# Kernel optimization log

Measured on AMD Instinct MI355X. Metric: run time of the kernel, lower is better.

## Reference

```python
"""Hybrid decoder block: forgetting attention (FoX) and differential attention run as parallel
branches on one sandwich-normalised input, merged by per-channel sigmoid gates, inside a
Conformer-style macaron pair of half-step SwiGLU FFNs. 16 learned meta tokens are prepended
before the first layer and dropped at the end.

Inputs:  x (BATCH, SEQ, D_MODEL) float32, meta_tokens (N_META, D_MODEL), per-layer weights
         stacked along a leading DEPTH axis.
Output:  (BATCH, SEQ, D_MODEL).
"""
import math, functools
import jax, jax.numpy as jnp
from jax import lax

D_MODEL = 4096
BATCH = 4
SEQ = 4096
DEPTH = 1

N_META = 16
Q_BLOCK = 128
FOX_HEADS = 16
FOX_HEAD_DIM = 128
DIFF_HEADS = 8
DIFF_HEAD_DIM = 128
D_FF = 11008
RMS_EPS = 1e-6
ALIBI_MAX_BIAS = 8.0

FOX_WIDTH = FOX_HEADS * FOX_HEAD_DIM
DIFF_QK_WIDTH = DIFF_HEADS * 2 * DIFF_HEAD_DIM
DIFF_V_WIDTH = DIFF_HEADS * 2 * DIFF_HEAD_DIM
IN_SPLITS = [FOX_WIDTH, 2 * FOX_WIDTH, 3 * FOX_WIDTH, 3 * FOX_WIDTH + FOX_HEADS,
             3 * FOX_WIDTH + FOX_HEADS + DIFF_QK_WIDTH,
             3 * FOX_WIDTH + FOX_HEADS + 2 * DIFF_QK_WIDTH,
             3 * FOX_WIDTH + FOX_HEADS + 2 * DIFF_QK_WIDTH + DIFF_V_WIDTH,
             3 * FOX_WIDTH + FOX_HEADS + 2 * DIFF_QK_WIDTH + DIFF_V_WIDTH + D_MODEL]
IN_COLS = IN_SPLITS[-1] + D_MODEL


def rms_norm(x, g):
    xf = x.astype(jnp.float32)
    y = xf * lax.rsqrt(jnp.mean(xf * xf, axis=-1, keepdims=True) + RMS_EPS)
    return (y * g.astype(jnp.float32)).astype(x.dtype)


def swiglu(x, w_gate, w_up, w_down):
    return (jax.nn.silu(x @ w_gate) * (x @ w_up)) @ w_down


def sweep_query_blocks(block_fn, q_args):
    """Apply block_fn(q_block_args, t_q) to the meta-token block (positions 0..N_META-1) and then
    to each Q_BLOCK-sized block of real positions; q_args are (B, L, ...) per-query arrays."""
    L = q_args[0].shape[1]
    n_blocks = (L - N_META) // Q_BLOCK
    meta_out = block_fn(tuple(a[:, :N_META] for a in q_args), jnp.arange(N_META, dtype=jnp.int32))

    def to_blocks(a):
        a = a[:, N_META:]
        a = a.reshape(a.shape[0], n_blocks, Q_BLOCK, *a.shape[2:])
        return jnp.moveaxis(a, 1, 0)

    t_real = N_META + jnp.arange(n_blocks * Q_BLOCK, dtype=jnp.int32).reshape(n_blocks, Q_BLOCK)
    real_out = lax.map(lambda xs: block_fn(xs[0], xs[1]),
                       (tuple(to_blocks(a) for a in q_args), t_real))
    real_out = jnp.moveaxis(real_out, 0, 1)
    real_out = real_out.reshape(real_out.shape[0], n_blocks * Q_BLOCK, *real_out.shape[3:])
    return jnp.concatenate([meta_out, real_out], axis=1)


def fox_block(q_args, t_q, k, v, c_k):
    """Forgetting attention for one query block.
    q (B,n,H,dh), c_q (B,n,H) cumulative log-forget at queries; k,v (B,L,H,dh); c_k (B,L,H)."""
    q, c_q = q_args
    k_pos = jnp.arange(k.shape[1], dtype=jnp.int32)
    s = jnp.einsum('bqhd,bkhd->bhqk', q, k, preferred_element_type=jnp.float32) * (FOX_HEAD_DIM ** -0.5)
    s = s + jnp.swapaxes(c_q, 1, 2)[..., None] - jnp.swapaxes(c_k, 1, 2)[:, :, None, :]
    causal = t_q[:, None] >= k_pos[None, :]
    s = jnp.where(causal, s, -jnp.inf)
    p = jax.nn.softmax(s, axis=-1).astype(v.dtype)
    return jnp.einsum('bhqk,bkhd->bqhd', p, v)


def diff_block(q_args, t_q, k, v, lam, slopes):
    """Differential attention with ALiBi for one query block.
    q (B,n,H,2,d); k (B,L,H,2,d); v (B,L,H,2d); lam scalar; slopes (H,)."""
    (q,) = q_args
    k_pos = jnp.arange(k.shape[1], dtype=jnp.int32)
    s = jnp.einsum('bqhcd,bkhcd->bhcqk', q, k, preferred_element_type=jnp.float32) * (DIFF_HEAD_DIM ** -0.5)
    dist = (t_q[:, None] - k_pos[None, :]).astype(jnp.float32)
    s = s - slopes[None, :, None, None, None] * dist[None, None, None]
    causal = t_q[:, None] >= k_pos[None, :]
    s = jnp.where(causal, s, -jnp.inf)
    p = jax.nn.softmax(s, axis=-1)
    a = p[:, :, 0] - lam * p[:, :, 1]
    return jnp.einsum('bhqk,bkhd->bqhd', a.astype(v.dtype), v)


def hybrid_mixer(u, w_in, b_forget, lambda_q1, lambda_k1, lambda_q2, lambda_k2, diff_subln_g,
                 w_o_fox, w_o_diff, w_out, lambda_init):
    B, L, _ = u.shape
    proj = u @ w_in
    fq, fk, fv, f_logit, dq, dk, dv, g_fox, g_diff = jnp.split(proj, IN_SPLITS, axis=-1)

    fq = fq.reshape(B, L, FOX_HEADS, FOX_HEAD_DIM)
    fk = fk.reshape(B, L, FOX_HEADS, FOX_HEAD_DIM)
    fv = fv.reshape(B, L, FOX_HEADS, FOX_HEAD_DIM)
    log_f = jax.nn.log_sigmoid(f_logit.astype(jnp.float32) + b_forget.astype(jnp.float32))
    c = jnp.cumsum(log_f, axis=1)
    fox_out = sweep_query_blocks(functools.partial(fox_block, k=fk, v=fv, c_k=c), (fq, c))

    dq = dq.reshape(B, L, DIFF_HEADS, 2, DIFF_HEAD_DIM)
    dk = dk.reshape(B, L, DIFF_HEADS, 2, DIFF_HEAD_DIM)
    dv = dv.reshape(B, L, DIFF_HEADS, 2 * DIFF_HEAD_DIM)
    f32 = jnp.float32
    lam = (jnp.exp(jnp.sum(lambda_q1.astype(f32) * lambda_k1.astype(f32)))
           - jnp.exp(jnp.sum(lambda_q2.astype(f32) * lambda_k2.astype(f32))) + lambda_init)
    slopes = jnp.exp2(-ALIBI_MAX_BIAS * jnp.arange(1, DIFF_HEADS + 1, dtype=f32) / DIFF_HEADS)
    diff_out = sweep_query_blocks(functools.partial(diff_block, k=dk, v=dv, lam=lam, slopes=slopes), (dq,))
    diff_out = rms_norm(diff_out, diff_subln_g) * (1.0 - lambda_init)

    y_fox = fox_out.reshape(B, L, FOX_WIDTH) @ w_o_fox
    y_diff = diff_out.reshape(B, L, DIFF_V_WIDTH) @ w_o_diff
    merged = jax.nn.sigmoid(g_fox) * y_fox + jax.nn.sigmoid(g_diff) * y_diff
    return merged @ w_out


def setup_inputs(seed: int = 0) -> dict:
    key = jax.random.key(seed)
    ks = jax.random.split(key, 24)
    f32 = jnp.float32

    def dense(k, shape):
        return jax.random.normal(k, shape, f32) * (shape[-2] ** -0.5)

    def gain(k, n):
        return 1.0 + 0.01 * jax.random.normal(k, (DEPTH, n), f32)

    return {
        "x": jax.random.normal(ks[0], (BATCH, SEQ, D_MODEL), f32),
        "meta_tokens": jax.random.normal(ks[1], (N_META, D_MODEL), f32),
        "ff1_pre_g": gain(ks[2], D_MODEL),
        "ff1_w_gate": dense(ks[3], (DEPTH, D_MODEL, D_FF)),
        "ff1_w_up": dense(ks[4], (DEPTH, D_MODEL, D_FF)),
        "ff1_w_down": dense(ks[5], (DEPTH, D_FF, D_MODEL)),
        "ff1_post_g": gain(ks[6], D_MODEL),
        "mix_pre_g": gain(ks[7], D_MODEL),
        "w_in": dense(ks[8], (DEPTH, D_MODEL, IN_COLS)),
        "b_forget": jax.random.uniform(ks[9], (DEPTH, FOX_HEADS), f32, 1.0, 3.0),
        "lambda_q1": 0.1 * jax.random.normal(ks[10], (DEPTH, DIFF_HEAD_DIM), f32),
        "lambda_k1": 0.1 * jax.random.normal(ks[11], (DEPTH, DIFF_HEAD_DIM), f32),
        "lambda_q2": 0.1 * jax.random.normal(ks[12], (DEPTH, DIFF_HEAD_DIM), f32),
        "lambda_k2": 0.1 * jax.random.normal(ks[13], (DEPTH, DIFF_HEAD_DIM), f32),
        "diff_subln_g": gain(ks[14], 2 * DIFF_HEAD_DIM),
        "w_o_fox": dense(ks[15], (DEPTH, FOX_WIDTH, D_MODEL)),
        "w_o_diff": dense(ks[16], (DEPTH, DIFF_V_WIDTH, D_MODEL)),
        "w_out": dense(ks[17], (DEPTH, D_MODEL, D_MODEL)),
        "mix_post_g": gain(ks[18], D_MODEL),
        "ff2_pre_g": gain(ks[19], D_MODEL),
        "ff2_w_gate": dense(ks[20], (DEPTH, D_MODEL, D_FF)),
        "ff2_w_up": dense(ks[21], (DEPTH, D_MODEL, D_FF)),
        "ff2_w_down": dense(ks[22], (DEPTH, D_FF, D_MODEL)),
        "ff2_post_g": gain(ks[23], D_MODEL),
    }


def reference(x, meta_tokens, ff1_pre_g, ff1_w_gate, ff1_w_up, ff1_w_down, ff1_post_g,
              mix_pre_g, w_in, b_forget, lambda_q1, lambda_k1, lambda_q2, lambda_k2, diff_subln_g,
              w_o_fox, w_o_diff, w_out, mix_post_g,
              ff2_pre_g, ff2_w_gate, ff2_w_up, ff2_w_down, ff2_post_g):
    B = x.shape[0]
    meta = jnp.broadcast_to(meta_tokens.astype(x.dtype)[None], (B, N_META, x.shape[-1]))
    h = jnp.concatenate([meta, x], axis=1)
    for layer in range(DEPTH):
        lambda_init = 0.8 - 0.6 * math.exp(-0.3 * layer)
        h = h + 0.5 * rms_norm(swiglu(rms_norm(h, ff1_pre_g[layer]), ff1_w_gate[layer],
                                      ff1_w_up[layer], ff1_w_down[layer]), ff1_post_g[layer])
        mix = hybrid_mixer(rms_norm(h, mix_pre_g[layer]), w_in[layer], b_forget[layer],
                           lambda_q1[layer], lambda_k1[layer], lambda_q2[layer], lambda_k2[layer],
                           diff_subln_g[layer], w_o_fox[layer], w_o_diff[layer], w_out[layer],
                           lambda_init)
        h = h + rms_norm(mix, mix_post_g[layer])
        h = h + 0.5 * rms_norm(swiglu(rms_norm(h, ff2_pre_g[layer]), ff2_w_gate[layer],
                                      ff2_w_up[layer], ff2_w_down[layer]), ff2_post_g[layer])
    return h[:, N_META:]
```

## Files before the change

kernel.hip:

```cpp
#include <hip/hip_runtime.h>
#include <cstdio>
#include <cstdint>
#ifndef EPI_NT
#define EPI_NT 1
#endif
#ifndef PG8_PRIO
#define PG8_PRIO 3
#endif
namespace pg8 {
#define PG8_LAS __attribute__((address_space(3)))
typedef unsigned short bf16_t;
typedef short bf16x8 __attribute__((ext_vector_type(8)));
typedef float f32x4 __attribute__((ext_vector_type(4)));
typedef unsigned u32x4 __attribute__((ext_vector_type(4)));
constexpr int BM = 256, BK = 64, HALF = 128, HTB = HALF * BK * 2  , STAGE_BYTES = 8 * HTB, NXCD = 8, WGM = 8;

__host__ __device__ __forceinline__ int lds_byte(int r, int c) { const int st = (r >> 4) * 2 + (c >> 5), rr = r & 15, cc = c & 31, ob = rr * 64 + cc * 2; return st * 1024 + (ob ^ (((ob >> 9) & 1) << 5)); }
__host__ __device__ __forceinline__ void stage_rc(int b, int& R, int& C) { const int st = b / 1024, sb = b % 1024, swz = sb ^ (((sb >> 9) & 1) << 5); R = (st >> 1) * 16 + swz / 64; C = (st & 1) * 32 + (swz % 64) / 2; }
__host__ __device__ __forceinline__ int perm32(int rho) { const int n = rho >> 4, i = rho & 15; return 8 * (i >> 2) + 4 * n + (i & 3); }

struct Unit { int pm, pn; };
struct Gemm { const bf16_t* A; const bf16_t* Bt; int M, N, K, lda, ldb; int pshA = 30, pshB = 30; size_t pstrA = 0, pstrB = 0; };

struct StaticOrder {
    int nM, nN, nwg, G, c, wgm, tr;
    __host__ __device__ void init(int M, int N, int G_, int c_, int wgm_ = WGM, int tr_ = 0) { nM = M / BM; nN = N / BM; nwg = nM * nN; G = G_; c = c_; wgm = wgm_; tr = tr_; }
    __host__ __device__ bool next(int i, Unit& u) const {
        const long L = (long)i * G + c; if (L >= nwg) return false;
        int wgid = (int)L; { const int q = nwg / NXCD, r = nwg % NXCD, xcd = wgid % NXCD, off = wgid / NXCD; wgid = (xcd < r ? xcd * (q + 1) : r * (q + 1) + (xcd - r) * q) + off; }
        const int nA = tr ? nN : nM, nB = tr ? nM : nN;
        const int nig = wgm * nB, gid = wgid / nig, fm = gid * wgm, gsz = (nA - fm) < wgm ? (nA - fm) : wgm;
        const int a = fm + ((wgid % nig) % gsz), b = (wgid % nig) / gsz;
        u.pm = tr ? b : a; u.pn = tr ? a : b; return true;
    }
    __device__ __forceinline__ void a_ready(const Unit&) const {}
    __device__ __forceinline__ void done(const Unit&) const {}
};

__device__ __forceinline__ unsigned cvt_pk_bf16(float lo, float hi) { unsigned r; asm volatile("v_cvt_pk_bf16_f32 %0, %1, %2" : "=v"(r) : "v"(lo), "v"(hi)); return r; }
__device__ __forceinline__ float sigm(float x) { return __builtin_amdgcn_rcpf(1.0f + __builtin_amdgcn_exp2f(-1.4426950408889634f * x)); }
__device__ __forceinline__ float bf_lo(unsigned w) { return __uint_as_float(w << 16); }
__device__ __forceinline__ float bf_hi(unsigned w) { return __uint_as_float(w & 0xffff0000u); }

struct EpiPlain {
    static constexpr bool PERM = true, AFTER_DRAIN = false;
    bf16_t* O; int ldc; float scale = 1.0f;
    __device__ __forceinline__ void operator()(const f32x4 (&acc)[2][2][4][2], const Unit& u, int wr, int wc, int fr, int fq) const {
        const int row0 = u.pm * BM + wr * 64 + fr; const int col0 = u.pn * BM + wc * 32 + 8 * fq;
#pragma unroll
        for (int ai = 0; ai < 2; ++ai)
#pragma unroll
            for (int m = 0; m < 4; ++m) { bf16_t* rowp = O + (size_t)(row0 + ai * HALF + m * 16) * ldc + col0;
#pragma unroll
                for (int bj = 0; bj < 2; ++bj) { const f32x4 v0 = acc[ai][bj][m][0] * scale, v1 = acc[ai][bj][m][1] * scale;
                    u32x4 w; w.x = cvt_pk_bf16(v0[0], v0[1]); w.y = cvt_pk_bf16(v0[2], v0[3]); w.z = cvt_pk_bf16(v1[0], v1[1]); w.w = cvt_pk_bf16(v1[2], v1[3]);
                    *(u32x4*)(rowp + bj * HALF) = w; } }
    }
};
struct EpiSwiGLU {
    static constexpr bool PERM = true, AFTER_DRAIN = false;
    bf16_t* O; size_t pstr;
    __device__ __forceinline__ void operator()(const f32x4 (&acc)[2][2][4][2], const Unit& u, int wr, int wc, int fr, int fq) const {
        const int row0 = u.pm * BM + wr * 64 + fr; const int col0 = ((u.pn * HALF) & 4095) + wc * 32 + 8 * fq; bf16_t* Op = O + (size_t)(u.pn >> 5) * pstr;
#pragma unroll
        for (int ai = 0; ai < 2; ++ai)
#pragma unroll
            for (int m = 0; m < 4; ++m) { bf16_t* rowp = Op + (size_t)(row0 + ai * HALF + m * 16) * 4096 + col0;
                const f32x4 g0 = acc[ai][0][m][0], g1 = acc[ai][0][m][1], u0 = acc[ai][1][m][0], u1 = acc[ai][1][m][1];
                f32x4 h0, h1;
#pragma unroll
                for (int i = 0; i < 4; ++i) { h0[i] = g0[i] * sigm(g0[i]) * u0[i]; h1[i] = g1[i] * sigm(g1[i]) * u1[i]; }
                u32x4 w; w.x = cvt_pk_bf16(h0[0], h0[1]); w.y = cvt_pk_bf16(h0[2], h0[3]); w.z = cvt_pk_bf16(h1[0], h1[1]); w.w = cvt_pk_bf16(h1[2], h1[3]);
                if (EPI_NT) __builtin_nontemporal_store(w, (u32x4*)rowp); else *(u32x4*)rowp = w; }
    }
};
constexpr float F8_HSCALE = 8.0f, F8_WSCALE = 1024.0f, F8_MAX = 416.0f, F8_USCALE = 16.0f, F8_WINSCALE = 512.0f;
__device__ __forceinline__ unsigned pack_fp8x4(float a, float b, float c, float d) {
    a = __builtin_fminf(__builtin_fmaxf(a, -F8_MAX), F8_MAX); b = __builtin_fminf(__builtin_fmaxf(b, -F8_MAX), F8_MAX); c = __builtin_fminf(__builtin_fmaxf(c, -F8_MAX), F8_MAX); d = __builtin_fminf(__builtin_fmaxf(d, -F8_MAX), F8_MAX);
    int w = 0; w = __builtin_amdgcn_cvt_pk_fp8_f32(a, b, w, false); w = __builtin_amdgcn_cvt_pk_fp8_f32(c, d, w, true); return (unsigned)w; }
struct EpiSwiGLU8 {
    static constexpr bool PERM = true, AFTER_DRAIN = false;
    unsigned char* O; size_t pstr; int pn_off = 0; float ascale = 1.0f;
    __device__ __forceinline__ void operator()(const f32x4 (&acc)[2][2][4][2], const Unit& u, int wr, int wc, int fr, int fq) const {
        const int pn = u.pn + pn_off;
        const int row0 = u.pm * BM + wr * 64 + fr; const int col0 = ((pn * HALF) & 4095) + wc * 32 + 8 * fq; unsigned char* Op = O + (size_t)(pn >> 5) * pstr;
#pragma unroll
        for (int ai = 0; ai < 2; ++ai)
#pragma unroll
            for (int m = 0; m < 4; ++m) { unsigned char* rowp = Op + (size_t)(row0 + ai * HALF + m * 16) * 4096 + col0;
                const f32x4 g0 = acc[ai][0][m][0] * ascale, g1 = acc[ai][0][m][1] * ascale, u0 = acc[ai][1][m][0] * ascale, u1 = acc[ai][1][m][1] * ascale;
                f32x4 h0, h1;
#pragma unroll
                for (int i = 0; i < 4; ++i) { h0[i] = g0[i] * sigm(g0[i]) * u0[i] * F8_HSCALE; h1[i] = g1[i] * sigm(g1[i]) * u1[i] * F8_HSCALE; }
                typedef unsigned u32x2 __attribute__((ext_vector_type(2)));
                u32x2 w; w.x = pack_fp8x4(h0[0], h0[1], h0[2], h0[3]); w.y = pack_fp8x4(h1[0], h1[1], h1[2], h1[3]);
                *(u32x2*)rowp = w; }
    }
};
struct EpiWin {
    static constexpr bool PERM = true, AFTER_DRAIN = false;
    bf16_t* QKV; bf16_t* GATES;
    __device__ __forceinline__ void operator()(const f32x4 (&acc)[2][2][4][2], const Unit& u, int wr, int wc, int fr, int fq) const {
        const int row0 = u.pm * BM + wr * 64 + fr;
        bf16_t* base; int ldc, colt;
        if (u.pn < 48) { base = QKV; ldc = 12288; colt = u.pn * BM; } else { base = GATES; ldc = 8192; colt = (u.pn - 48) * BM; }
        const int col0 = colt + wc * 32 + 8 * fq;
#pragma unroll
        for (int ai = 0; ai < 2; ++ai)
#pragma unroll
            for (int m = 0; m < 4; ++m) { bf16_t* rowp = base + (size_t)(row0 + ai * HALF + m * 16) * ldc + col0;
#pragma unroll
                for (int bj = 0; bj < 2; ++bj) { const f32x4 v0 = acc[ai][bj][m][0], v1 = acc[ai][bj][m][1];
                    u32x4 w; w.x = cvt_pk_bf16(v0[0], v0[1]); w.y = cvt_pk_bf16(v0[2], v0[3]); w.z = cvt_pk_bf16(v1[0], v1[1]); w.w = cvt_pk_bf16(v1[2], v1[3]);
                    if (EPI_NT) __builtin_nontemporal_store(w, (u32x4*)(rowp + bj * HALF)); else *(u32x4*)(rowp + bj * HALF) = w; } }
    }
};
struct MidNone { static constexpr bool ON = false; int tmid; __device__ __forceinline__ void operator()(f32x4 (&)[2][2][4][2], const Unit&, int, int, int, int) const {} };
struct MidGate {
    static constexpr bool ON = true;
    int tmid; const bf16_t* G;
    __device__ __forceinline__ void operator()(f32x4 (&acc)[2][2][4][2], const Unit& u, int wr, int wc, int fr, int fq) const {
        asm volatile("" : "+v"(fr), "+v"(fq));
        const int row0 = u.pm * BM + wr * 64 + fr; const int col0 = u.pn * BM + wc * 32 + 8 * fq;
#pragma unroll
        for (int ai = 0; ai < 2; ++ai)
#pragma unroll
            for (int m = 0; m < 4; ++m) { const bf16_t* grow = G + (size_t)(row0 + ai * HALF + m * 16) * 8192 + col0;
#pragma unroll
                for (int bj = 0; bj < 2; ++bj) {
                    const u32x4 gf = *(const u32x4*)(grow + bj * HALF), gd = *(const u32x4*)(grow + 4096 + bj * HALF);
                    const unsigned fw[4] = {gf.x, gf.y, gf.z, gf.w}, dw[4] = {gd.x, gd.y, gd.z, gd.w};
#pragma unroll
                    for (int q = 0; q < 4; ++q) {
                        const float r0 = (1.0f + __builtin_amdgcn_exp2f(-1.4426950408889634f * bf_lo(dw[q]))) * __builtin_amdgcn_rcpf(1.0f + __builtin_amdgcn_exp2f(-1.4426950408889634f * bf_lo(fw[q])));
                        const float r1 = (1.0f + __builtin_amdgcn_exp2f(-1.4426950408889634f * bf_hi(dw[q]))) * __builtin_amdgcn_rcpf(1.0f + __builtin_amdgcn_exp2f(-1.4426950408889634f * bf_hi(fw[q])));
                        acc[ai][bj][m][q >> 1][2 * (q & 1)] *= r0; acc[ai][bj][m][q >> 1][2 * (q & 1) + 1] *= r1; } }
                asm volatile("" : "+v"(acc[ai][0][m][0]), "+v"(acc[ai][0][m][1]), "+v"(acc[ai][1][m][0]), "+v"(acc[ai][1][m][1]) :: "memory"); }
    }
};
struct EpiGateOut {
    static constexpr bool PERM = true, AFTER_DRAIN = false;
    bf16_t* O; const bf16_t* G;
    __device__ __forceinline__ void operator()(const f32x4 (&acc)[2][2][4][2], const Unit& u, int wr, int wc, int fr, int fq) const {
        const int row0 = u.pm * BM + wr * 64 + fr; const int col0 = u.pn * BM + wc * 32 + 8 * fq;
#pragma unroll
        for (int ai = 0; ai < 2; ++ai)
#pragma unroll
            for (int m = 0; m < 4; ++m) { const size_t row = (size_t)(row0 + ai * HALF + m * 16);
#pragma unroll
                for (int bj = 0; bj < 2; ++bj) { const int col = col0 + bj * HALF;
                    const u32x4 gw = *(const u32x4*)(G + row * 8192 + 4096 + col);
                    f32x4 v0 = acc[ai][bj][m][0], v1 = acc[ai][bj][m][1];
                    v0[0] *= sigm(bf_lo(gw.x)); v0[1] *= sigm(bf_hi(gw.x)); v0[2] *= sigm(bf_lo(gw.y)); v0[3] *= sigm(bf_hi(gw.y));
                    v1[0] *= sigm(bf_lo(gw.z)); v1[1] *= sigm(bf_hi(gw.z)); v1[2] *= sigm(bf_lo(gw.w)); v1[3] *= sigm(bf_hi(gw.w));
                    u32x4 w; w.x = cvt_pk_bf16(v0[0], v0[1]); w.y = cvt_pk_bf16(v0[2], v0[3]); w.z = cvt_pk_bf16(v1[0], v1[1]); w.w = cvt_pk_bf16(v1[2], v1[3]);
                    *(u32x4*)(O + row * 4096 + col) = w; } }
    }
};

typedef int i32x4 __attribute__((ext_vector_type(4)));
typedef int i32x8 __attribute__((ext_vector_type(8)));
__device__ __forceinline__ i32x8 cat8(bf16x8 a, bf16x8 b) { const i32x4 x = __builtin_bit_cast(i32x4, a), y = __builtin_bit_cast(i32x4, b); return __builtin_shufflevector(x, y, 0, 1, 2, 3, 4, 5, 6, 7); }
template <class Epi, class Sched, bool ALIGN_EPI, class Mid = MidNone, bool F8 = false>
__device__ __forceinline__ void gemm_phase(PG8_LAS unsigned char* lds, const int tid, const Gemm g, const Sched& S, const Epi& E, const Mid MH = Mid{}) {
    const int wid = __builtin_amdgcn_readfirstlane(tid >> 6), lane = tid & 63, wr = wid >> 2, wc = wid & 3, fr = lane & 15, fq = lane >> 4;
    const int K = g.K, nt = K / BK;
    unsigned voffA[2], voffB[2];
#pragma unroll
    for (int i = 0; i < 2; ++i) { int R, C; stage_rc(tid * 16 + i * 8192, R, C); const int Rb = Epi::PERM ? ((R & ~31) + perm32(R & 31)) : R;
        voffA[i] = (unsigned)(R * g.lda + C) * 2u; voffB[i] = (unsigned)(Rb * g.ldb + C) * 2u; }
    const size_t kstep = (size_t)(BK * 2);
    const size_t hstepA = (size_t)HALF * g.lda * 2, hstepB = (size_t)HALF * g.ldb * 2;
    const size_t tstepA = 2 * hstepA, tstepB = 2 * hstepB;
    const unsigned ldsw = (unsigned)wid * 1024u;
    const int aoff = lds_byte(wr * 64 + fr, fq * 8), boff = lds_byte(wc * 32 + fr, fq * 8);
#define PG8_SA(b, h) (((b) * 2 + (h)) * HTB)
#define PG8_SB(b, h) ((4 + (b) * 2 + (h)) * HTB)
#define PG8_STAGE(bufoff, gbase, voff) do { _Pragma("unroll") for (int _i = 0; _i < 2; ++_i) \
        __builtin_amdgcn_global_load_lds((const unsigned*)((const char*)(gbase) + (voff)[_i]), (PG8_LAS unsigned*)(lds + (bufoff) + ldsw + _i * 8192), 16, 0, 0); } while (0)
#define PG8_LDA(dst, b, h) do { _Pragma("unroll") for (int m = 0; m < 4; ++m) _Pragma("unroll") for (int k = 0; k < 2; ++k) dst[m][k] = *(const PG8_LAS bf16x8*)(lds + PG8_SA(b, h) + aoff + m * 2048 + k * 1024); } while (0)
#define PG8_LDB(dst, b, h) do { _Pragma("unroll") for (int n = 0; n < 2; ++n) _Pragma("unroll") for (int k = 0; k < 2; ++k) dst[n][k] = *(const PG8_LAS bf16x8*)(lds + PG8_SB(b, h) + boff + n * 2048 + k * 1024); } while (0)
#define PG8_MMA(ai, bj, At, Bt) do { if (PG8_PRIO) __builtin_amdgcn_s_setprio(PG8_PRIO); _Pragma("unroll") for (int m = 0; m < 4; ++m) _Pragma("unroll") for (int n = 0; n < 2; ++n) { \
        if constexpr (F8) { asm volatile("v_mfma_scale_f32_16x16x128_f8f6f4 %0, %1, %2, %0, %3, %3 op_sel_hi:[0,0,0]" : "+v"(acc[ai][bj][m][n]) : "v"(cat8(Bt[n][0], Bt[n][1])), "v"(cat8(At[m][0], At[m][1])), "v"(f8one)); }   \
        else { _Pragma("unroll") for (int k = 0; k < 2; ++k) acc[ai][bj][m][n] = __builtin_amdgcn_mfma_f32_16x16x32_bf16(Bt[n][k], At[m][k], acc[ai][bj][m][n], 0, 0, 0); } } \
        if (PG8_PRIO) __builtin_amdgcn_s_setprio(0); } while (0)
#define PG8_WAIT_V(n) asm volatile("s_waitcnt vmcnt(" #n ")" ::: "memory")
#define PG8_WAIT_L(n) asm volatile("s_waitcnt lgkmcnt(" #n ")" ::: "memory")
#define PG8_BAR __builtin_amdgcn_s_barrier()
#define PG8_SCHED __builtin_amdgcn_sched_barrier(0)
    Unit cur, nxt; int ui = 0;
    if (!S.next(0, cur)) return;
    f32x4 acc[2][2][4][2];
#pragma unroll
    for (int a = 0; a < 2; ++a)
#pragma unroll
        for (int b = 0; b < 2; ++b)
#pragma unroll
            for (int m = 0; m < 4; ++m)
#pragma unroll
                for (int n = 0; n < 2; ++n) acc[a][b][m][n] = (f32x4){0.f, 0.f, 0.f, 0.f};
    bf16x8 At[4][2], B0[2][2], B1[2][2];
    int f8one = 0x7F7F7F7F; if constexpr (F8) asm volatile("" : "+v"(f8one));
    const char* cA = (const char*)g.A + (size_t)cur.pm * tstepA; const char* cB = (const char*)g.Bt + (size_t)cur.pn * tstepB;
    S.a_ready(cur);
    PG8_STAGE(PG8_SB(0, 0), cB, voffB); PG8_STAGE(PG8_SB(0, 1), cB + hstepB, voffB); PG8_STAGE(PG8_SA(0, 0), cA, voffA); PG8_STAGE(PG8_SA(0, 1), cA + hstepA, voffA);
    if (wr == 1) PG8_BAR;
    PG8_WAIT_V(2); PG8_BAR;
    PG8_STAGE(PG8_SB(1, 0), cB + kstep, voffB); PG8_STAGE(PG8_SA(1, 0), cA + kstep, voffA); PG8_STAGE(PG8_SB(1, 1), cB + hstepB + kstep, voffB);
    PG8_WAIT_V(6); PG8_BAR;
    for (;;) {
        const bool has_next = S.next(ui + 1, nxt);
        const char* nA = has_next ? (const char*)g.A + (size_t)nxt.pm * tstepA : cA; const char* nB = has_next ? (const char*)g.Bt + (size_t)nxt.pn * tstepB : cB;
        for (int t = 0; t < nt; t += 2) {
            const bool last = (t == nt - 2);
            const char* a1 = cA + (size_t)(t >> g.pshA) * g.pstrA + (size_t)((t & ((1 << g.pshA) - 1)) + 1) * kstep;
            const int t2 = t + 2;
            const char* a2 = last ? nA : cA + (size_t)(t2 >> g.pshA) * g.pstrA + (size_t)(t2 & ((1 << g.pshA) - 1)) * kstep;
            const char* b2 = last ? nB : cB + (size_t)(t2 >> g.pshB) * g.pstrB + (size_t)(t2 & ((1 << g.pshB) - 1)) * kstep;
            const char* a3 = a2 + kstep; const char* b3 = b2 + kstep;
            if (last && has_next) S.a_ready(nxt);
            if constexpr (Mid::ON) { if (t == MH.tmid) MH(acc, cur, wr, wc, fr, fq); }
            PG8_LDB(B0, 0, 0); PG8_LDB(B1, 0, 1); PG8_SCHED; PG8_LDA(At, 0, 0); PG8_STAGE(PG8_SA(1, 1), a1 + hstepA, voffA);
            PG8_WAIT_V(8); PG8_WAIT_L(0); PG8_BAR; PG8_MMA(0, 0, At, B0); PG8_MMA(0, 1, At, B1); PG8_BAR; PG8_SCHED;
            PG8_LDA(At, 0, 1); PG8_STAGE(PG8_SB(0, 0), b2, voffB); PG8_STAGE(PG8_SB(0, 1), b2 + hstepB, voffB); PG8_STAGE(PG8_SA(0, 0), a2, voffA);
            PG8_WAIT_V(8); PG8_WAIT_L(0); PG8_BAR; PG8_MMA(1, 0, At, B0); PG8_MMA(1, 1, At, B1); PG8_BAR; PG8_SCHED;
            PG8_LDB(B0, 1, 0); PG8_LDB(B1, 1, 1); PG8_SCHED; PG8_LDA(At, 1, 0); PG8_STAGE(PG8_SA(0, 1), a2 + hstepA, voffA);
            PG8_WAIT_V(8); PG8_WAIT_L(0); PG8_BAR; PG8_MMA(0, 0, At, B0); PG8_MMA(0, 1, At, B1); PG8_BAR; PG8_SCHED;
            PG8_LDA(At, 1, 1); PG8_STAGE(PG8_SB(1, 0), b3, voffB); PG8_STAGE(PG8_SB(1, 1), b3 + hstepB, voffB); PG8_STAGE(PG8_SA(1, 0), a3, voffA);
            PG8_WAIT_V(8); PG8_WAIT_L(0); PG8_BAR; PG8_MMA(1, 0, At, B0); PG8_MMA(1, 1, At, B1); PG8_BAR; PG8_SCHED;
        }
        if constexpr (ALIGN_EPI) { if (wr == 0) PG8_BAR; }
        if constexpr (F8) {
            asm volatile("s_nop 15\n\ts_nop 15" : "+v"(acc[0][0][0][0]), "+v"(acc[0][0][0][1]), "+v"(acc[0][0][1][0]), "+v"(acc[0][0][1][1]), "+v"(acc[0][0][2][0]), "+v"(acc[0][0][2][1]), "+v"(acc[0][0][3][0]), "+v"(acc[0][0][3][1]),
                                                   "+v"(acc[0][1][0][0]), "+v"(acc[0][1][0][1]), "+v"(acc[0][1][1][0]), "+v"(acc[0][1][1][1]), "+v"(acc[0][1][2][0]), "+v"(acc[0][1][2][1]), "+v"(acc[0][1][3][0]), "+v"(acc[0][1][3][1]) :: "memory");
            asm volatile("" : "+v"(acc[1][0][0][0]), "+v"(acc[1][0][0][1]), "+v"(acc[1][0][1][0]), "+v"(acc[1][0][1][1]), "+v"(acc[1][0][2][0]), "+v"(acc[1][0][2][1]), "+v"(acc[1][0][3][0]), "+v"(acc[1][0][3][1]),
                              "+v"(acc[1][1][0][0]), "+v"(acc[1][1][0][1]), "+v"(acc[1][1][1][0]), "+v"(acc[1][1][1][1]), "+v"(acc[1][1][2][0]), "+v"(acc[1][1][2][1]), "+v"(acc[1][1][3][0]), "+v"(acc[1][1][3][1]) :: "memory"); }
        E(acc, cur, wr, wc, fr, fq); S.done(cur);
        if (!has_next) break;
#pragma unroll
        for (int a = 0; a < 2; ++a)
#pragma unroll
            for (int b = 0; b < 2; ++b)
#pragma unroll
                for (int m = 0; m < 4; ++m)
#pragma unroll
                    for (int n = 0; n < 2; ++n) acc[a][b][m][n] = (f32x4){0.f, 0.f, 0.f, 0.f};
        cur = nxt; cA = nA; cB = nB; ++ui;
        if constexpr (ALIGN_EPI) { if (wr == 1) PG8_BAR; }
    }
    PG8_WAIT_V(0);
    if constexpr (!ALIGN_EPI) { if (wr == 0) PG8_BAR; }
    PG8_BAR;
#undef PG8_SA
#undef PG8_SB
#undef PG8_STAGE
#undef PG8_LDA
#undef PG8_LDB
#undef PG8_MMA
#undef PG8_WAIT_V
#undef PG8_WAIT_L
#undef PG8_BAR
#undef PG8_SCHED
}
}
#ifndef ATT_PRIO
#define ATT_PRIO 2
#endif
#ifndef ATT_STAGGER
#define ATT_STAGGER 0
#endif
namespace att {
typedef unsigned short bf16_t;
typedef short bf16x8 __attribute__((ext_vector_type(8)));
typedef short s16x4 __attribute__((ext_vector_type(4)));
typedef float f32x16 __attribute__((ext_vector_type(16)));
typedef float f32x4 __attribute__((ext_vector_type(4)));
typedef unsigned u32x4 __attribute__((ext_vector_type(4)));
constexpr int D = 128, NW = 8, QBLK = 32, KVBLK = 64, QB = NW * QBLK;
constexpr int SHM_V = KVBLK * D * 2, SHM_K = KVBLK * D * 2;
constexpr int OFF_WS = 2 * SHM_V + 2 * SHM_K;
constexpr int OFF_BIAS = OFF_WS + NW * 64 * 4;
constexpr int OFF_Q = OFF_BIAS + 2 * 64 * 4;
constexpr int OFF_OST = 69632;
constexpr int OST_PITCH = 136, OST_WAVE = 32 * OST_PITCH * 2;
constexpr int LDS_BYTES = OFF_OST + NW * OST_WAVE;
static_assert(OFF_Q + 16 <= OFF_OST, "attention LDS map");
constexpr int PKV = 12288;
constexpr int PO = 6144;
constexpr int META_ROW0 = 16384;
constexpr float SCALE = 0.08838834764831845f;
constexpr float C2 = 1.4426950408889634f * SCALE;
constexpr float THR = 8.f;
constexpr unsigned WBIG = 0x40000000u;

#define KSWZ(row, colB) ((row) * 256 + ((colB) ^ (((row) & 7) << 4)))
#define SBAR() __builtin_amdgcn_sched_barrier(0)
__device__ __forceinline__ int v_st(int k, int c) { const int kk = (k & ~0xC) | ((k & 4) << 1) | ((k & 8) >> 1); return ((kk >> 3) * 4 + (c >> 5)) * 512 + ((kk & 7) * 32 + (c & 31)) * 2; }
__device__ __forceinline__ int v_rd_base(int lane) { return ((lane & 3) << 3) | (((lane >> 2) & 3) << 6) | (((lane >> 4) & 1) << 5) | (((lane >> 5) & 1) << 8); }
constexpr int v_rd_off(int d0, int ks, int half) { return d0 * 512 + ks * 4096 + half * 2048; }
__device__ __forceinline__ int crow(int r, int hi) { return (r & 3) + 8 * (r >> 2) + 4 * hi; }
__device__ __forceinline__ unsigned cvtpk(float lo, float hi) { unsigned r; asm volatile("v_cvt_pk_bf16_f32 %0, %1, %2" : "=v"(r) : "v"(lo), "v"(hi)); return r; }
__device__ __forceinline__ bf16x8 load8(const bf16_t* p) { return *reinterpret_cast<const bf16x8*>(p); }

__device__ __forceinline__ void mask_tile(f32x16& p0, f32x16& p1, int dq) {
    const float NEG = -__builtin_inff();
#pragma unroll
    for (int r = 0; r < 16; ++r) {
        const int c = (r & 3) + 8 * (r >> 2);
        if ((unsigned)(dq - c) >= WBIG) p0[r] = NEG;
        if ((unsigned)(dq - c - 32) >= WBIG) p1[r] = NEG;
    }
}
__device__ __forceinline__ void mask_tile0(f32x16& p0, f32x16& p1) {
    const float NEG = -__builtin_inff();
#pragma unroll
    for (int r = 0; r < 16; ++r) { p0[r] = NEG; if (r < 8) p1[r] = NEG; }
}
__device__ __forceinline__ void partialSM(f32x16& p0, f32x16& p1, float& m_reg, float& mn, float& alpha) {
    float pmax = p0[0]; for (int r = 1; r < 16; ++r) pmax = fmaxf(pmax, p0[r]); for (int r = 0; r < 16; ++r) pmax = fmaxf(pmax, p1[r]);
    { auto rr = __builtin_amdgcn_permlane32_swap(__float_as_uint(pmax), __float_as_uint(pmax), false, false);
      pmax = fmaxf(__uint_as_float(rr[0]), __uint_as_float(rr[1])); }
    if (__builtin_expect(__all((pmax - m_reg) * SCALE <= THR), 1)) { mn = m_reg; alpha = 1.f; }
    else { mn = fmaxf(m_reg, pmax); alpha = __builtin_amdgcn_exp2f((m_reg - mn) * C2); m_reg = mn; }
    const float mnL = -mn * C2;
    for (int r = 0; r < 16; ++r) p0[r] = fmaf(p0[r], C2, mnL); for (int r = 0; r < 16; ++r) p1[r] = fmaf(p1[r], C2, mnL);
    for (int r = 0; r < 16; ++r) p0[r] = __builtin_amdgcn_exp2f(p0[r]);
}
__device__ __forceinline__ void finishSM(f32x16& p0, f32x16& p1, float alpha, float& l_reg, bf16x8& pa0, bf16x8& pa1, bf16x8& pa2, bf16x8& pa3) {
    for (int r = 0; r < 16; ++r) p1[r] = __builtin_amdgcn_exp2f(p1[r]);
    float ps = 0; for (int r = 0; r < 16; ++r) ps += p0[r]; for (int r = 0; r < 16; ++r) ps += p1[r];
    { auto rr = __builtin_amdgcn_permlane32_swap(__float_as_uint(ps), __float_as_uint(ps), false, false);
      ps = __uint_as_float(rr[0]) + __uint_as_float(rr[1]); }
    l_reg = l_reg * alpha + ps;
#define PK4(P, B_, OUT) do { unsigned a0 = cvtpk(P[B_+0], P[B_+1]), a1 = cvtpk(P[B_+2], P[B_+3]);                          \
        unsigned b0 = cvtpk(P[B_+4], P[B_+5]), b1 = cvtpk(P[B_+6], P[B_+7]);                                             \
        auto r0 = __builtin_amdgcn_permlane32_swap(a0, b0, false, false); auto r1 = __builtin_amdgcn_permlane32_swap(a1, b1, false, false); \
        u32x4 w = {r0[0], r1[0], r0[1], r1[1]}; OUT = *reinterpret_cast<bf16x8*>(&w); } while (0)
    PK4(p0, 0, pa0); PK4(p0, 8, pa1); PK4(p1, 0, pa2); PK4(p1, 8, pa3);
#undef PK4
}
template <int KB>
__device__ __forceinline__ void qkt(f32x16& p0, f32x16& p1, const char* K_lds, int r32, int hi, const bf16x8* qr, const float* bias_l) {
    { const f32x4* bb = (const f32x4*)(bias_l + KB * 64 + 4 * hi);
#pragma unroll
      for (int g = 0; g < 4; ++g) { const f32x4 b0 = bb[2 * g], b1 = bb[8 + 2 * g];
#pragma unroll
          for (int i = 0; i < 4; ++i) { p0[4 * g + i] = b0[i]; p1[4 * g + i] = b1[i]; } } }
    const char* kb[4];
#pragma unroll
    for (int dd = 0; dd < 4; ++dd) kb[dd] = K_lds + KB * SHM_K + KSWZ(r32, (dd * 16 + hi * 8) * 2);
    if (ATT_PRIO & 1) __builtin_amdgcn_s_setprio(1);
#pragma unroll
    for (int d0 = 0; d0 < 8; ++d0) { const char* a = kb[d0 & 3] + (d0 >> 2) * 128;
        bf16x8 b0 = *reinterpret_cast<const bf16x8*>(a);
        bf16x8 b1 = *reinterpret_cast<const bf16x8*>(a + 32 * 256);
        p0 = __builtin_amdgcn_mfma_f32_32x32x16_bf16(b0, qr[d0], p0, 0, 0, 0);
        p1 = __builtin_amdgcn_mfma_f32_32x32x16_bf16(b1, qr[d0], p1, 0, 0, 0); }
    if (ATT_PRIO & 1) __builtin_amdgcn_s_setprio(0);
}
template <int VB>
__device__ __forceinline__ void pv_tile(f32x16* o, int vb0, bf16x8 pa0, bf16x8 pa1, bf16x8 pa2, bf16x8 pa3) {
#define TRRD(dst, off) asm volatile("ds_read_b64_tr_b16 %0, %1 offset:%2" : "=&v"(dst) : "v"(vb0), "i"(off) : "memory")
#define PV_D0(d0) do { s16x4 l0, l1, l2, l3, h0, h1, h2, h3; constexpr int b_ = VB * SHM_V + v_rd_off(d0, 0, 0);     \
        TRRD(l0, b_); TRRD(h0, b_ + 2048); TRRD(l1, b_ + 4096); TRRD(h1, b_ + 6144); TRRD(l2, b_ + 8192); TRRD(h2, b_ + 10240); TRRD(l3, b_ + 12288); TRRD(h3, b_ + 14336); \
        asm volatile("s_waitcnt lgkmcnt(0)" ::: "memory"); SBAR();   \
        o[d0] = __builtin_amdgcn_mfma_f32_32x32x16_bf16(pa0, (bf16x8){l0[0], l0[1], l0[2], l0[3], h0[0], h0[1], h0[2], h0[3]}, o[d0], 0, 0, 0);   \
        o[d0] = __builtin_amdgcn_mfma_f32_32x32x16_bf16(pa1, (bf16x8){l1[0], l1[1], l1[2], l1[3], h1[0], h1[1], h1[2], h1[3]}, o[d0], 0, 0, 0);   \
        o[d0] = __builtin_amdgcn_mfma_f32_32x32x16_bf16(pa2, (bf16x8){l2[0], l2[1], l2[2], l2[3], h2[0], h2[1], h2[2], h2[3]}, o[d0], 0, 0, 0);   \
        o[d0] = __builtin_amdgcn_mfma_f32_32x32x16_bf16(pa3, (bf16x8){l3[0], l3[1], l3[2], l3[3], h3[0], h3[1], h3[2], h3[3]}, o[d0], 0, 0, 0); } while (0)
    if (ATT_PRIO & 2) __builtin_amdgcn_s_setprio(1);
    PV_D0(0); PV_D0(1); PV_D0(2); PV_D0(3);
    if (ATT_PRIO & 2) __builtin_amdgcn_s_setprio(0);
#undef PV_D0
#undef TRRD
}

struct BlockRef { const bf16_t* Q; const bf16_t* K; const bf16_t* V; bf16_t* O; const float* kb; float sl2; int rowb; int P0; int jlo; int probe; };
struct Seam { bf16x8 qr[8]; bf16x8 st_v0, st_v1, st_k0, st_k1; float st_b; };

#define VMW() asm volatile("s_waitcnt vmcnt(0)" ::: "memory")
#define VMWN(n) asm volatile("s_waitcnt vmcnt(%0)" :: "i"(n) : "memory")
__device__ __forceinline__ bf16x8 load8o(const bf16_t* base, unsigned byteoff) { return *reinterpret_cast<const bf16x8*>((const char*)base + byteoff); }
__device__ __forceinline__ void sload(Seam& S, const BlockRef& R, int j, int sr, int sc, int wid, int lane) {
    if (R.probe) j = R.jlo;
    const int rb = (j == 0) ? (META_ROW0 - 48) : (R.rowb + 64 * (j - 1));
    const unsigned o0 = (unsigned)((rb + sr) * PKV + sc) * 2u, o1 = (unsigned)((rb + 32 + sr) * PKV + sc) * 2u;
    S.st_v0 = load8o(R.V, o0); S.st_v1 = load8o(R.V, o1);
    S.st_k0 = load8o(R.K, o0); S.st_k1 = load8o(R.K, o1);
    if (wid == 0) { const int e = 64 * j + lane; S.st_b = R.kb ? R.kb[e] : R.sl2 * (float)(e - (R.P0 + QB)); }
}
__device__ __forceinline__ float row_bias(const BlockRef& R, int wid, int r32) { const int rr = wid * QBLK + r32; return R.kb ? R.kb[R.P0 + rr] : R.sl2 * (float)(rr - QB); }
#define SWRITE_K(bf) do { *(bf16x8*)(K_lds + (bf) * SHM_K + kws) = S.st_k0; *(bf16x8*)(K_lds + (bf) * SHM_K + kws + 32 * 256) = S.st_k1; \
                          if (wid == 0) bias_l[(bf) * 64 + lane] = S.st_b; } while (0)
#define SWRITE_V(bf) do { *(bf16x8*)(V_lds + (bf) * SHM_V + vst0) = S.st_v0; *(bf16x8*)(V_lds + (bf) * SHM_V + vst0 + 8192) = S.st_v1; } while (0)

__device__ __forceinline__ void attn_prime(const int tid, const BlockRef& cur, char* lds, Seam& S) {
    const int wid = __builtin_amdgcn_readfirstlane(tid >> 6), lane = tid & 63, r32 = lane & 31, hi = lane >> 5;
    const int sr = tid >> 4, sc = (tid & 15) * 8, kws = KSWZ(sr, sc * 2); char* K_lds = lds + 2 * SHM_V; float* bias_l = (float*)(lds + OFF_BIAS);
#pragma unroll
    for (int d0 = 0; d0 < 8; ++d0) S.qr[d0] = load8o(cur.Q, (unsigned)((wid * QBLK + r32) * PKV + d0 * 16 + hi * 8) * 2u);
    sload(S, cur, cur.jlo, sr, sc, wid, lane); VMW(); SWRITE_K(0);
    __syncthreads();
}
__device__ __forceinline__ void attn_block(const int tid, const BlockRef& cur, const BlockRef& nxt, char* lds, Seam& S) {
    const int wid = __builtin_amdgcn_readfirstlane(tid >> 6), lane = tid & 63, r32 = lane & 31, hi = lane >> 5;
    const int j0 = cur.jlo, NT = (cur.P0 + QB - 1) / KVBLK + 1 - j0;
    const int qlo = cur.P0 + wid * QBLK, qm = qlo + r32 - 4 * hi;
    char* V_lds = lds; char* K_lds = lds + 2 * SHM_V;
    float* ws = (float*)(lds + OFF_WS) + wid * 64; float* li_l = ws, * al_l = ws + 32;
    float* bias_l = (float*)(lds + OFF_BIAS);
    float m_reg = -1e30f, l_reg = 0; f32x16 o[4] = {};
    const int sr = tid >> 4, sc = (tid & 15) * 8, vst0 = v_st(sr, sc), kws = KSWZ(sr, sc * 2);
    const int vb0 = (int)(uintptr_t)V_lds + v_rd_base(lane);
#define RESC(a) do { if (__any((a) < 1.f)) { if (hi == 0) al_l[r32] = (a); asm volatile("s_waitcnt lgkmcnt(0)" ::: "memory");              \
                     for (int d_ = 0; d_ < 4; ++d_) for (int r = 0; r < 16; ++r) o[d_][r] *= al_l[crow(r, hi)]; } } while (0)
#define MASKT(P0_, P1_, t) do { const int kb_ = (j0 + (t)) * KVBLK; if (kb_ + KVBLK - 1 > qlo) mask_tile(P0_, P1_, qm - kb_); } while (0)
    f32x16 pA0, pA1, pB0, pB1; float mnA, mnB, alA, alB; bf16x8 pa0, pa1, pa2, pa3;
    SWRITE_V(0); SBAR();
    if (NT > 1) sload(S, cur, j0 + 1, sr, sc, wid, lane);
    SBAR(); qkt<0>(pA0, pA1, K_lds, r32, hi, S.qr, bias_l);
    if (j0 == 0) mask_tile0(pA0, pA1);
    partialSM(pA0, pA1, m_reg, mnA, alA);
    if (NT > 1) { VMW(); SWRITE_V(1); SWRITE_K(1); }
    __syncthreads();
#define HALF_STEP(PX0, PX1, mnX, alX, PY0, PY1, alY, t, KB, VB, SB) do {                                                      \
        SBAR(); if (ATT_STAGGER && wid >= 4) __builtin_amdgcn_s_sleep(ATT_STAGGER); SBAR(); if ((t) + 1 < NT) { sload(S, cur, j0 + (t) + 1, sr, sc, wid, lane); SBAR(); }     \
        qkt<KB>(PX0, PX1, K_lds, r32, hi, S.qr, bias_l);                                                                      \
        finishSM(PY0, PY1, alY, l_reg, pa0, pa1, pa2, pa3); SBAR();                                                           \
        pv_tile<VB>(o, vb0, pa0, pa1, pa2, pa3); MASKT(PX0, PX1, (t)); partialSM(PX0, PX1, m_reg, mnX, alX);       \
        __syncthreads();                                                                                                      \
        if ((t) + 1 < NT) { VMW(); SWRITE_V(SB); SWRITE_K(SB); }                                                              \
        RESC(alX); __syncthreads(); } while (0)
    for (int t = 1; t + 1 < NT; t += 2) {
        HALF_STEP(pB0, pB1, mnB, alB, pA0, pA1, alA, t, 1, 0, 0);
        HALF_STEP(pA0, pA1, mnA, alA, pB0, pB1, alB, t + 1, 0, 1, 1);
    }
    constexpr bool even = false;
    if (even) { SBAR(); qkt<1>(pB0, pB1, K_lds, r32, hi, S.qr, bias_l); SBAR(); }
    sload(S, nxt, nxt.jlo, sr, sc, wid, lane); SBAR();
#pragma unroll
    for (int d0 = 0; d0 < 8; ++d0) S.qr[d0] = load8o(nxt.Q, (unsigned)((wid * QBLK + r32) * PKV + d0 * 16 + hi * 8) * 2u);
    SBAR();
    finishSM(pA0, pA1, alA, l_reg, pa0, pa1, pa2, pa3); SBAR();
    pv_tile<0>(o, vb0, pa0, pa1, pa2, pa3);
    if (even) { MASKT(pB0, pB1, NT - 1); partialSM(pB0, pB1, m_reg, mnB, alB); __syncthreads(); RESC(alB);
        finishSM(pB0, pB1, alB, l_reg, pa0, pa1, pa2, pa3); SBAR(); pv_tile<1>(o, vb0, pa0, pa1, pa2, pa3); }
    SBAR(); VMWN(8); SWRITE_K(0); SBAR();
    if (hi == 0) li_l[r32] = l_reg; asm volatile("s_waitcnt lgkmcnt(0)" ::: "memory");
    float rli[16];
#pragma unroll
    for (int r = 0; r < 16; ++r) rli[r] = __builtin_amdgcn_rcpf(li_l[crow(r, hi)]);
    bf16_t* Ow = cur.O + (size_t)(wid * QBLK) * PO;
    bf16_t* stg = (bf16_t*)(lds + OFF_OST + wid * OST_WAVE);
#pragma unroll
    for (int r = 0; r < 16; ++r) { const int orow = crow(r, hi);
#pragma unroll
        for (int d0 = 0; d0 < 4; ++d0) { const float v = o[d0][r] * rli[r];
            const float vn = __int_as_float(__builtin_amdgcn_mov_dpp(__float_as_int(v), 0xB1, 0xF, 0xF, true));
            if ((r32 & 1) == 0) *(unsigned*)(stg + orow * OST_PITCH + d0 * 32 + r32) = cvtpk(v, vn); } }
    asm volatile("s_waitcnt lgkmcnt(0)" ::: "memory");
#pragma unroll
    for (int i = 0; i < 8; ++i) { const int row = i * 4 + (lane >> 4), ch = lane & 15;
        const u32x4 v = *(const u32x4*)(stg + row * OST_PITCH + ch * 8);
        *(u32x4*)(Ow + (size_t)row * PO + ch * 8) = v; }
    __syncthreads();
#undef RESC
#undef MASKT
#undef HALF_STEP
}
#undef VMW
#undef VMWN
#undef SWRITE_K
#undef SWRITE_V
#undef KSWZ
#undef SBAR
}
constexpr int NWAVES = 8;
constexpr int DM = 4096, NB = 4, SEQ = 4096, NMETA = 16, DFF = 11008;
constexpr int MR = NB * SEQ;
constexpr int MT = MR + 256;
constexpr int NGU = 2 * DFF;
constexpr int NIN = 20736;
constexpr int PQKV = 12288, PGATE = 8192, PAO = 6144;
#ifndef GU_F8
#define GU_F8 1
#endif
#ifndef GATES_F8
#define GATES_F8 1
#endif
#ifndef PU_PAD
#define PU_PAD 0
#endif
constexpr int PU = DM + PU_PAD;
constexpr size_t WD_PSTR = (size_t)4096 * 4096;
constexpr int EKV = 4160;
constexpr float RMS_EPS = 1e-6f;
constexpr float LOG2E = 1.4426950408889634f;
constexpr float ISCALE = 11.313708498984761f;
constexpr float LAMBDA_INIT = 0.2f;

constexpr size_t MiB = 1u << 20;
constexpr size_t WS_CTL = 0, CTL_ZERO_BYTES = 1 * MiB;
constexpr size_t WS_KB = 1 * MiB;
constexpr size_t WS_FLOG = 3 * MiB;
constexpr size_t WS_JLO = 5 * MiB;
constexpr size_t WS_WGU = 8 * MiB;
constexpr size_t WS_WD = 180 * MiB;
constexpr size_t WS_P = WS_WGU;
constexpr size_t WS_WIN = 276 * MiB;
constexpr size_t WS_WGU8 = WS_WIN;
constexpr int GU8_TILES = 22, GU8_ROW0 = (86 - GU8_TILES) * 256;
constexpr size_t WS_WIN8 = WS_WIN + 96 * MiB;
constexpr size_t WS_U8 = 1412 * MiB;
constexpr size_t WS_WO = 438 * MiB;
constexpr size_t WS_WOUT = 470 * MiB;
constexpr size_t WS_U = 502 * MiB;
constexpr size_t WS_Y = 632 * MiB;
constexpr size_t WS_BIG = 762 * MiB;
constexpr size_t WS_GATES = WS_BIG + 390 * MiB;
constexpr size_t WS_AO = 1412 * MiB;
constexpr size_t WS_MG = 1604 * MiB;
constexpr size_t WS_END = 1732 * MiB;
static_assert((size_t)NGU * DM * 2 <= 172 * MiB && (size_t)3 * DM * 4096 * 2 <= 96 * MiB && (size_t)NIN * DM * 2 <= 162 * MiB && (size_t)MT * DM * 2 <= 130 * MiB && (size_t)MT * PU * 2 <= 130 * MiB, "ws map");
static_assert((size_t)MT * DFF * 2 <= 650 * MiB && (size_t)MT * PQKV * 2 <= 390 * MiB && (size_t)MT * PGATE * 2 <= 260 * MiB && (size_t)MR * DM * 4 <= 258 * MiB, "ws map");
static_assert((size_t)NB * 16 * EKV * 4 <= 2 * MiB && (size_t)MT * 16 * 4 <= 2 * MiB, "ws map");
constexpr int CW_BAR = 4096;
constexpr int CW_CQ2 = 8448;
constexpr int CW_CQ = 8320;
constexpr int CW_Q = 8192;
constexpr float SKIP_TH = 44.0f;

constexpr int RING_OFF = 0, RING_BYTES = 131072;
constexpr int LDSCTL_OFF = 139264, MISC_OFF = LDSCTL_OFF + 320;
constexpr int LDS_BYTES = 147456;
static_assert(MISC_OFF + 128 <= LDS_BYTES && att::LDS_BYTES <= LDSCTL_OFF && RING_BYTES <= LDSCTL_OFF, "LDS map");

#define GAS __attribute__((address_space(1)))
#define LAS __attribute__((address_space(3)))
typedef unsigned short bf16;
typedef unsigned v4u __attribute__((ext_vector_type(4)));
typedef unsigned v2u __attribute__((ext_vector_type(2)));
typedef float f32x4 __attribute__((ext_vector_type(4)));
typedef GAS unsigned gu32;
#define RLX_AGENT __ATOMIC_RELAXED, __HIP_MEMORY_SCOPE_AGENT
#define LDS_WAIT() asm volatile("s_waitcnt lgkmcnt(0)" ::: "memory")
#define VM_WAIT() asm volatile("s_waitcnt vmcnt(0)" ::: "memory")
__device__ __forceinline__ unsigned f2bf(float f) { unsigned u = __builtin_bit_cast(unsigned, f); return (u + 0x7fffu + ((u >> 16) & 1u)) >> 16; }
__device__ __forceinline__ unsigned pk2(float lo, float hi) { return f2bf(lo) | (f2bf(hi) << 16); }
__device__ __forceinline__ float bflo(unsigned w) { return __uint_as_float(w << 16); }
__device__ __forceinline__ float bfhi(unsigned w) { return __uint_as_float(w & 0xffff0000u); }

#define XB_TMO      128
#define XB_XCNT(j)  (256  + 64 * (j))
#define XB_XSUB(j)  (1280 + 64 * (j))
#define XB_XGEN(j)  (2304 + 64 * (j))
#define XB_TOP      3328
#define XB_TOPGEN   3392
#define XCD_BAR_WORDS 3456
#define XB_SPIN_CAP (1u << 22)

__device__ __forceinline__ unsigned xb_ld(unsigned* p)              { return __hip_atomic_load(p, __ATOMIC_RELAXED, __HIP_MEMORY_SCOPE_AGENT); }
__device__ __forceinline__ unsigned xb_add(unsigned* p, unsigned v) { return __hip_atomic_fetch_add(p, v, __ATOMIC_RELAXED, __HIP_MEMORY_SCOPE_AGENT); }
__device__ __forceinline__ unsigned xb_xcc_id() { return (unsigned)__builtin_amdgcn_s_getreg((3 << 11) | 20) & 0xFu; }
#define XB_SPIN(cond, bar) do { unsigned _sp = 0; while (cond) { __builtin_amdgcn_s_sleep(1); \
    if ((++_sp & 255u) == 0u) { if (xb_ld(&(bar)[XB_TMO])) break; if (_sp > XB_SPIN_CAP) { atomicAdd(&(bar)[XB_TMO], 1u); break; } } } } while (0)

struct XcdBarrier {
    unsigned* bar; unsigned x;
    volatile LAS unsigned* st;
};
__device__ __forceinline__ XcdBarrier xcd_barrier_post(unsigned* bar, volatile LAS unsigned* st, int tid) {
    XcdBarrier b; b.bar = bar; b.x = xb_xcc_id(); b.st = st;
    if (tid == 0) (void)xb_add(&bar[XB_XCNT(b.x)], 1u);
    return b;
}
__device__ __forceinline__ void xcd_barrier_complete(unsigned* bar, unsigned x, unsigned& nloc, unsigned& nx) {
    const unsigned G = gridDim.x * gridDim.y * gridDim.z;
    unsigned sum, cnt, mine, sp = 0u;
    for (;;) {
        sum = 0u; cnt = 0u; mine = 0u;
#pragma unroll
        for (unsigned j = 0; j < 16; ++j) { const unsigned c = xb_ld(&bar[XB_XCNT(j)]); sum += c; cnt += (c > 0u) ? 1u : 0u; mine = (j == x) ? c : mine; }
        if (sum == G) break;
        __builtin_amdgcn_s_sleep(1);
        if ((++sp & 255u) == 0u) { if (xb_ld(&bar[XB_TMO])) break; if (sp > XB_SPIN_CAP) { atomicAdd(&bar[XB_TMO], 1u); break; } }
    }
    nloc = mine > 0u ? mine : 1u; nx = cnt > 0u ? cnt : 1u;
}
__device__ __forceinline__ void xcd_barrier(const XcdBarrier& b, int tid) {
    asm volatile("s_waitcnt vmcnt(0)" ::: "memory");
    __syncthreads();
    if (tid == 0) {
        unsigned* bar = b.bar;
        __builtin_amdgcn_s_waitcnt(0);
        unsigned nloc = b.st[0], nx = b.st[1];
        if (nloc == 0u) { xcd_barrier_complete(bar, b.x, nloc, nx); b.st[0] = nloc; b.st[1] = nx; }
        const unsigned old = xb_add(&bar[XB_XSUB(b.x)], 1u);
        const unsigned gen = old / nloc;
        if (old + 1u == (gen + 1u) * nloc) {
            __builtin_amdgcn_fence(__ATOMIC_RELEASE, "agent");
            asm volatile("s_waitcnt vmcnt(0)" ::: "memory");
            const unsigned og = xb_add(&bar[XB_TOP], 1u);
            const unsigned tg = og / nx;
            if (og + 1u == (tg + 1u) * nx) xb_add(&bar[XB_TOPGEN], 1u);
            else XB_SPIN(xb_ld(&bar[XB_TOPGEN]) == tg, bar);
            __builtin_amdgcn_fence(__ATOMIC_ACQUIRE, "agent");
            xb_add(&bar[XB_XGEN(b.x)], 1u);
            asm volatile("s_waitcnt vmcnt(0)" ::: "memory");
        } else {
            XB_SPIN(xb_ld(&bar[XB_XGEN(b.x)]) == gen, bar);
            __builtin_amdgcn_fence(__ATOMIC_ACQUIRE, "agent");
            asm volatile("s_waitcnt vmcnt(0)" ::: "memory");
        }
    }
    __syncthreads();
}

typedef const __attribute__((address_space(4))) char* KP;
__device__ __forceinline__ KP kargs() { KP p = (KP)__builtin_amdgcn_kernarg_segment_ptr(); asm volatile("" : "+s"(p)); return p; }
template <class T> __device__ __forceinline__ T* karg(KP kp, int i) { return *(T* const __attribute__((address_space(4)))*)(kp + 8 * i); }
enum { A_X = 0, A_META, A_G_FF1_PRE, A_W_GATE1, A_W_UP1, A_W_DOWN1, A_G_FF1_POST, A_G_MIX_PRE, A_W_IN, A_B_FORGET, A_LQ1, A_LK1, A_LQ2, A_LK2, A_G_SUBLN, A_W_O_FOX, A_W_O_DIFF, A_W_OUT,
       A_G_MIX_POST, A_G_FF2_PRE, A_W_GATE2, A_W_UP2, A_W_DOWN2, A_G_FF2_POST, A_OUT, A_WS };
struct Frame {
    LAS unsigned char* lds;
    int tid, lane, wave;
    int vcu, G;
};
__device__ __forceinline__ void frame_refresh(Frame& F) {
    int l; asm volatile("v_mbcnt_lo_u32_b32 %0, -1, 0\n\tv_mbcnt_hi_u32_b32 %0, -1, %0" : "=v"(l));
    F.lane = l; F.tid = F.wave * 64 + l;
}
template <class T> __device__ __forceinline__ T* wsp(KP kp, size_t off) { return (T*)(karg<unsigned char>(kp, A_WS) + off); }

__device__ __forceinline__ float wave_sum(float v) {
#pragma unroll
    for (int o = 1; o < 64; o <<= 1) v += __shfl_xor(v, o);
    return v;
}
__device__ __forceinline__ void tr_item(const float* W, int N, int k0, int ns, bf16* WT, size_t ldt, int nd, int kd, LAS float* scr, int lane) {
#pragma unroll 8
    for (int i = 0; i < 32; ++i) { const int kk = 2 * i + (lane >> 5); scr[kk * 33 + (lane & 31)] = W[(size_t)(k0 + kk) * N + ns + (lane & 31)]; }
    LDS_WAIT(); asm volatile("" ::: "memory");
    const int c = lane & 7;
#pragma unroll
    for (int j = 0; j < 4; ++j) { const int n = (lane >> 3) + 8 * j; const LAS float* s = scr + (8 * c) * 33 + n;
        v4u o; o.x = pk2(s[0 * 33], s[1 * 33]); o.y = pk2(s[2 * 33], s[3 * 33]); o.z = pk2(s[4 * 33], s[5 * 33]); o.w = pk2(s[6 * 33], s[7 * 33]);
        *(GAS v4u*)(WT + (size_t)(nd + n) * ldt + kd + 8 * c) = o; }
    LDS_WAIT(); asm volatile("" ::: "memory");
}
__device__ __forceinline__ void tr_item8(const float* W, int N, int k0, int ns, unsigned char* WT8, size_t ldt, int nd, int kd, LAS float* scr, int lane, float sc) {
#pragma unroll 8
    for (int i = 0; i < 32; ++i) { const int kk = 2 * i + (lane >> 5); scr[kk * 33 + (lane & 31)] = W[(size_t)(k0 + kk) * N + ns + (lane & 31)]; }
    LDS_WAIT(); asm volatile("" ::: "memory");
    const int c = lane & 7;
#pragma unroll
    for (int j = 0; j < 4; ++j) { const int n = (lane >> 3) + 8 * j; const LAS float* s = scr + (8 * c) * 33 + n;
        v2u o; o.x = pg8::pack_fp8x4(s[0 * 33] * sc, s[1 * 33] * sc, s[2 * 33] * sc, s[3 * 33] * sc); o.y = pg8::pack_fp8x4(s[4 * 33] * sc, s[5 * 33] * sc, s[6 * 33] * sc, s[7 * 33] * sc);
        *(GAS v2u*)(WT8 + (size_t)(nd + n) * ldt + kd + 8 * c) = o; }
    LDS_WAIT(); asm volatile("" ::: "memory");
}
template <int WHICH  >
__device__ __forceinline__ void convert_ffn(Frame& F, KP kp, int a_gate, int a_up, int a_down) {
    unsigned char* WGU8 = wsp<unsigned char>(kp, WS_WGU8);
    const float* wg = karg<const float>(kp, a_gate); const float* wu = karg<const float>(kp, a_up); const float* wd = karg<const float>(kp, a_down);
    bf16* WGU = wsp<bf16>(kp, WS_WGU); bf16* WD = wsp<bf16>(kp, WS_WD);
    LAS float* scr = (LAS float*)(F.lds + RING_OFF + F.wave * 16384);
    const int gw = F.vcu * NWAVES + F.wave, NGW = F.G * NWAVES;
    constexpr int NBG = NGU / 32;
    constexpr int I_GU = (DM / 64) * NBG, I_D = (DFF / 64) * (DM / 32);
    constexpr int LO = (WHICH & 1) ? 0 : I_GU, HI = (WHICH & 2) ? I_GU + I_D : I_GU;
    for (int it = LO + gw; it < HI; it += NGW) {
        if (it < I_GU) { const int kb = it / NBG, nb = it % NBG, pn = nb >> 3, w8 = nb & 7;
            if ((WHICH & 4) && 32 * nb >= GU8_ROW0) tr_item8(w8 < 4 ? wg : wu, DFF, 64 * kb, 128 * pn + 32 * (w8 & 3), WGU8, 4096, 32 * nb - GU8_ROW0, 64 * kb, scr, F.lane, pg8::F8_WINSCALE);
            else tr_item(w8 < 4 ? wg : wu, DFF, 64 * kb, 128 * pn + 32 * (w8 & 3), WGU, DM, 32 * nb, 64 * kb, scr, F.lane); }
        else { const int r = it - I_GU, kb = r / (DM / 32), nb = r % (DM / 32);
            tr_item(wd, DM, 64 * kb, 32 * nb, WD + (size_t)(kb >> 6) * WD_PSTR, 4096, 32 * nb, (64 * kb) & 4095, scr, F.lane); }
    }
}
__device__ __forceinline__ void convert_down_queue8(Frame& F, KP kp, int a_down, int cw) {
    const float* wd = karg<const float>(kp, a_down); unsigned char* WD8 = wsp<unsigned char>(kp, WS_WD);
    unsigned* qhead = wsp<unsigned>(kp, WS_CTL) + cw;
    LAS float* scr = (LAS float*)(F.lds + RING_OFF + F.wave * 16384);
    constexpr int TOTAL = (DFF / 64) * (DM / 32), CHUNK = 16;
    for (;;) {
        unsigned base = 0u; if (F.lane == 0) base = __hip_atomic_fetch_add(qhead, (unsigned)CHUNK, __ATOMIC_RELAXED, __HIP_MEMORY_SCOPE_AGENT);
        base = (unsigned)__builtin_amdgcn_readfirstlane((int)base);
        if (base >= (unsigned)TOTAL) break;
        const int end = (int)base + CHUNK < TOTAL ? (int)base + CHUNK : TOTAL;
        for (int r = (int)base; r < end; ++r) { const int kb = r / (DM / 32), nb = r % (DM / 32); tr_item8(wd, DM, 64 * kb, 32 * nb, WD8 + (size_t)(kb >> 6) * WD_PSTR, 4096, 32 * nb, (64 * kb) & 4095, scr, F.lane, pg8::F8_WSCALE); }
    }
}
__device__ __forceinline__ void convert_down_queue(Frame& F, KP kp, int a_down, int cw) {
    const float* wd = karg<const float>(kp, a_down); bf16* WD = wsp<bf16>(kp, WS_WD);
    unsigned* qhead = wsp<unsigned>(kp, WS_CTL) + cw;
    LAS float* scr = (LAS float*)(F.lds + RING_OFF + F.wave * 16384);
    constexpr int TOTAL = (DFF / 64) * (DM / 32), CHUNK = 16;
    for (;;) {
        unsigned base = 0u; if (F.lane == 0) base = __hip_atomic_fetch_add(qhead, (unsigned)CHUNK, __ATOMIC_RELAXED, __HIP_MEMORY_SCOPE_AGENT);
        base = (unsigned)__builtin_amdgcn_readfirstlane((int)base);
        if (base >= (unsigned)TOTAL) break;
        const int end = (int)base + CHUNK < TOTAL ? (int)base + CHUNK : TOTAL;
        for (int r = (int)base; r < end; ++r) { const int kb = r / (DM / 32), nb = r % (DM / 32); tr_item(wd, DM, 64 * kb, 32 * nb, WD + (size_t)(kb >> 6) * WD_PSTR, 4096, 32 * nb, (64 * kb) & 4095, scr, F.lane); }
    }
}
__device__ __forceinline__ int win_src_col(int nd) {
    if (nd < 2048) return nd;
    if (nd < 4096) return 6160 + (nd - 2048);
    if (nd < 6144) return 2048 + (nd - 4096);
    if (nd < 8192) return 4096 + (nd - 6144);
    if (nd < 10240) return 8208 + (nd - 8192);
    if (nd < 12288) return 10256 + (nd - 10240);
    if (nd < 16384) return 12304 + (nd - 12288);
    if (nd < 20480) return 16400 + (nd - 16384);
    return 6144;
}
__device__ __forceinline__ void convert_mixer_queue(Frame& F, KP kp) {
    const float* w_in = karg<const float>(kp, A_W_IN); const float* w_o_fox = karg<const float>(kp, A_W_O_FOX); const float* w_o_diff = karg<const float>(kp, A_W_O_DIFF); const float* w_out = karg<const float>(kp, A_W_OUT);
    bf16* WIN = wsp<bf16>(kp, WS_WIN); bf16* WO = wsp<bf16>(kp, WS_WO); bf16* WOUT = wsp<bf16>(kp, WS_WOUT); unsigned char* WIN8 = wsp<unsigned char>(kp, WS_WIN8);
    unsigned* qhead = wsp<unsigned>(kp, WS_CTL) + CW_CQ;
    LAS float* scr = (LAS float*)(F.lds + RING_OFF + F.wave * 16384);
    constexpr int NBI = 641;
    constexpr int I_IN = (DM / 64) * NBI, I_OF = (2048 / 64) * (DM / 32), I_OUT = (DM / 64) * (DM / 32), TOTAL = I_IN + 2 * I_OF + I_OUT, CHUNK = 16;
    for (;;) {
        unsigned base = 0u; if (F.lane == 0) base = __hip_atomic_fetch_add(qhead, (unsigned)CHUNK, __ATOMIC_RELAXED, __HIP_MEMORY_SCOPE_AGENT);
        base = (unsigned)__builtin_amdgcn_readfirstlane((int)base);
        if (base >= (unsigned)TOTAL) break;
        const int end = (int)base + CHUNK < TOTAL ? (int)base + CHUNK : TOTAL;
        for (int it = (int)base; it < end; ++it) {
            int r = it;
            if (r < I_IN) { const int kb = r / NBI, nb = r % NBI, nd = 32 * nb;
                if (GATES_F8 && nd >= 12288 && nd < 20480) tr_item8(w_in, 20496, 64 * kb, win_src_col(nd), WIN8, 4096, nd - 12288, 64 * kb, scr, F.lane, pg8::F8_WINSCALE);
                else tr_item(w_in, 20496, 64 * kb, win_src_col(nd), WIN, DM, nd, 64 * kb, scr, F.lane);
                continue; } r -= I_IN;
            if (r < I_OF) { const int kb = r / (DM / 32), nb = r % (DM / 32); tr_item(w_o_fox, DM, 64 * kb, 32 * nb, WO, 4096, 32 * nb, 64 * kb, scr, F.lane); continue; } r -= I_OF;
            if (r < I_OF) { const int kb = r / (DM / 32), nb = r % (DM / 32); tr_item(w_o_diff, DM, 64 * kb, 32 * nb, WO, 4096, 32 * nb, 2048 + 64 * kb, scr, F.lane); continue; } r -= I_OF;
            { const int kb = r / (DM / 32), nb = r % (DM / 32); tr_item(w_out, DM, 64 * kb, 32 * nb, WOUT, DM, 32 * nb, 64 * kb, scr, F.lane); }
        }
    }
}
__device__ __forceinline__ void gain_to_lds(Frame& F, const float* g, int off) {
    const GAS f32x4* s = (const GAS f32x4*)g; LAS f32x4* d = (LAS f32x4*)(F.lds + off);
    for (int i = F.tid; i < DM / 4; i += NWAVES * 64) d[i] = s[i];
}
__device__ __forceinline__ void row_load_f32(const float* p, int lane, f32x4 (&v)[16]) {
    const GAS f32x4* r = (const GAS f32x4*)p + lane;
#pragma unroll
    for (int j = 0; j < 16; ++j) v[j] = r[64 * j];
}
__device__ __forceinline__ void row_load_bf16p(const bf16* p, int lane, v2u (&w)[16]) {
    const GAS v2u* r = (const GAS v2u*)p + lane;
#pragma unroll
    for (int j = 0; j < 16; ++j) w[j] = r[64 * j];
}
__device__ __forceinline__ f32x4 unpack4(v2u w) { return (f32x4){bflo(w.x), bfhi(w.x), bflo(w.y), bfhi(w.y)}; }
__device__ __forceinline__ float row_rstd_p(const v2u (&w)[16]) {
    float s = 0.f;
#pragma unroll
    for (int j = 0; j < 16; ++j) { const f32x4 v = unpack4(w[j]); s += (v.x * v.x + v.y * v.y) + (v.z * v.z + v.w * v.w); }
    return 1.0f / sqrtf(wave_sum(s) * (1.0f / DM) + RMS_EPS);
}
__device__ __forceinline__ void row_store_f32(float* p, int lane, const f32x4 (&v)[16]) {
    GAS f32x4* r = (GAS f32x4*)p + lane;
#pragma unroll
    for (int j = 0; j < 16; ++j) r[64 * j] = v[j];
}
__device__ __forceinline__ void row_store_bf16(bf16* p, int lane, const f32x4 (&v)[16]) {
    GAS v2u* o = (GAS v2u*)p + lane;
#pragma unroll
    for (int j = 0; j < 16; ++j) { v2u w; w.x = pk2(v[j].x, v[j].y); w.y = pk2(v[j].z, v[j].w); o[64 * j] = w; }
}
__device__ __forceinline__ float row_rstd(const f32x4 (&v)[16]) {
    float s = 0.f;
#pragma unroll
    for (int j = 0; j < 16; ++j) s += (v[j].x * v[j].x + v[j].y * v[j].y) + (v[j].z * v[j].z + v[j].w * v[j].w);
    return 1.0f / sqrtf(wave_sum(s) * (1.0f / DM) + RMS_EPS);
}
__device__ __forceinline__ void row_norm_store_both(bf16* orow, unsigned char* o8row, int lane, const f32x4 (&v)[16], float rstd, const LAS f32x4* g) {
    GAS v2u* o = (GAS v2u*)orow + lane; GAS unsigned* o8 = (GAS unsigned*)o8row + lane;
#pragma unroll
    for (int j = 0; j < 16; ++j) { const f32x4 gg = g[lane + 64 * j]; const float a = v[j].x * rstd * gg.x, b = v[j].y * rstd * gg.y, c = v[j].z * rstd * gg.z, d = v[j].w * rstd * gg.w;
        v2u w; w.x = pk2(a, b); w.y = pk2(c, d); o[64 * j] = w;
        o8[64 * j] = pg8::pack_fp8x4(a * pg8::F8_USCALE, b * pg8::F8_USCALE, c * pg8::F8_USCALE, d * pg8::F8_USCALE); }
}
__device__ __forceinline__ void row_norm_store_bf16(bf16* orow, int lane, const f32x4 (&v)[16], float rstd, const LAS f32x4* g) {
    GAS v2u* o = (GAS v2u*)orow + lane;
#pragma unroll
    for (int j = 0; j < 16; ++j) { const f32x4 gg = g[lane + 64 * j]; v2u w; w.x = pk2(v[j].x * rstd * gg.x, v[j].y * rstd * gg.y); w.y = pk2(v[j].z * rstd * gg.z, v[j].w * rstd * gg.w); o[64 * j] = w; }
}

typedef short s_bf16x8 __attribute__((ext_vector_type(8)));
template <int NX, class Task>
__device__ __forceinline__ void skinny16(Frame& F, int K, int ntasks, const Task& T) {
    const int wid = F.wave, lane = F.lane, fr = lane & 15, fq = lane >> 4;
    LAS f32x4* part = (LAS f32x4*)(F.lds + RING_OFF);
    const int spw = K / 256;
    for (int task = blockIdx.x; task < ntasks; task += F.G) {
        const bf16* xp[NX]; const bf16* yp; int ldx, ldy; T.ptrs(task, xp, yp, ldx, ldy);
        f32x4 acc[NX];
#pragma unroll
        for (int n = 0; n < NX; ++n) acc[n] = (f32x4){0.f, 0.f, 0.f, 0.f};
        const unsigned koff = (unsigned)(wid * spw * 32 + 8 * fq);
        const unsigned ylane = (unsigned)(fr * ldy), xlane = (unsigned)(fr * ldx);
        for (int s = 0; s < spw; s += 8) {
            s_bf16x8 yv[8], xv[NX][8];
#pragma unroll
            for (int i = 0; i < 8; ++i) if (s + i < spw) { const unsigned k = koff + 32u * (unsigned)(s + i);
                yv[i] = *(const GAS s_bf16x8*)((const GAS char*)yp + (size_t)((ylane + T.ykoff(k)) * 2u));
#pragma unroll
                for (int n = 0; n < NX; ++n) xv[n][i] = *(const GAS s_bf16x8*)((const GAS char*)xp[n] + (size_t)((xlane + T.xkoff(k)) * 2u)); }
#pragma unroll
            for (int i = 0; i < 8; ++i) if (s + i < spw) {
#pragma unroll
                for (int n = 0; n < NX; ++n) acc[n] = __builtin_amdgcn_mfma_f32_16x16x32_bf16(xv[n][i], yv[i], acc[n], 0, 0, 0); }
        }
#pragma unroll
        for (int n = 0; n < NX; ++n) part[(wid * NX + n) * 64 + lane] = acc[n];
        LDS_WAIT(); __syncthreads();
        if (wid == 0) { f32x4 v[NX];
#pragma unroll
            for (int n = 0; n < NX; ++n) { v[n] = part[n * 64 + lane];
#pragma unroll
                for (int w = 1; w < NWAVES; ++w) v[n] = v[n] + part[(w * NX + n) * 64 + lane]; }
            T.store(task, fr, fq, v); }
        LDS_WAIT(); __syncthreads();
    }
}
__device__ __forceinline__ float sigm_f(float x) { return __builtin_amdgcn_rcpf(1.0f + __builtin_amdgcn_exp2f(-LOG2E * x)); }
constexpr size_t HID_PSTR = (size_t)MT * 4096;
struct SkGateUp {
    const bf16* WGU; const bf16* U; bf16* HID;
    __device__ __forceinline__ unsigned ykoff(unsigned k) const { return k; }
    __device__ __forceinline__ unsigned xkoff(unsigned k) const { return k; }
    __device__ __forceinline__ void ptrs(int t, const bf16* (&xp)[2], const bf16*& yp, int& ldx, int& ldy) const { xp[0] = WGU + (size_t)(256 * (t >> 3) + 16 * (t & 7)) * DM; xp[1] = xp[0] + (size_t)128 * DM; yp = U + (size_t)MR * PU; ldx = DM; ldy = PU; }
    __device__ __forceinline__ void store(int t, int fr, int fq, const f32x4 (&v)[2]) const {
        v2u w; w.x = pk2(v[0][0] * sigm_f(v[0][0]) * v[1][0], v[0][1] * sigm_f(v[0][1]) * v[1][1]); w.y = pk2(v[0][2] * sigm_f(v[0][2]) * v[1][2], v[0][3] * sigm_f(v[0][3]) * v[1][3]);
        const int c = 16 * t + 4 * fq; *(GAS v2u*)(HID + (size_t)(c >> 12) * HID_PSTR + (size_t)(MR + fr) * 4096 + (c & 4095)) = w; }
};
struct SkDown {
    const bf16* WD; const bf16* HID; bf16* Y;
    __device__ __forceinline__ unsigned ykoff(unsigned k) const { return (k >> 12) * (unsigned)HID_PSTR + (k & 4095u); }
    __device__ __forceinline__ unsigned xkoff(unsigned k) const { return (k >> 12) * (unsigned)WD_PSTR + (k & 4095u); }
    __device__ __forceinline__ void ptrs(int t, const bf16* (&xp)[1], const bf16*& yp, int& ldx, int& ldy) const { xp[0] = WD + (size_t)(16 * t) * 4096; yp = HID + (size_t)MR * 4096; ldx = 4096; ldy = 4096; }
    __device__ __forceinline__ void store(int t, int fr, int fq, const f32x4 (&v)[1]) const {
        v2u w; w.x = pk2(v[0][0], v[0][1]); w.y = pk2(v[0][2], v[0][3]); *(GAS v2u*)(Y + (size_t)(MR + fr) * DM + 16 * t + 4 * fq) = w; }
};
struct SkWin {
    const bf16* WIN; const bf16* U; bf16* QKV; float* FLOG;
    __device__ __forceinline__ unsigned ykoff(unsigned k) const { return k; }
    __device__ __forceinline__ unsigned xkoff(unsigned k) const { return k; }
    __device__ __forceinline__ void ptrs(int t, const bf16* (&xp)[1], const bf16*& yp, int& ldx, int& ldy) const { ldx = DM; ldy = PU;
        if (t < 1025) { xp[0] = WIN + (size_t)20480 * DM; yp = U + (size_t)(16 * t) * PU; } else { xp[0] = WIN + (size_t)(4096 + 16 * (t - 1025)) * DM; yp = U + (size_t)MR * PU; } }
    __device__ __forceinline__ void store(int t, int fr, int fq, const f32x4 (&v)[1]) const {
        if (t < 1025) { *(GAS f32x4*)(FLOG + (size_t)(16 * t + fr) * 16 + 4 * fq) = v[0]; }
        else { v2u w; w.x = pk2(v[0][0], v[0][1]); w.y = pk2(v[0][2], v[0][3]); *(GAS v2u*)(QKV + (size_t)(MR + fr) * PQKV + 4096 + 16 * (t - 1025) + 4 * fq) = w; } }
};
constexpr int G0_OFF = 0, G1_OFF = 16384;

__device__ __forceinline__ void phase_norm0(Frame& F, KP kp) {
    const float* x = karg<const float>(kp, A_X); const float* meta = karg<const float>(kp, A_META); bf16* U = wsp<bf16>(kp, WS_U);
    gain_to_lds(F, karg<const float>(kp, A_G_FF1_PRE), G0_OFF); LDS_WAIT(); __syncthreads();
    const LAS f32x4* g0 = (const LAS f32x4*)(F.lds + G0_OFF);
    const int gw = F.vcu * NWAVES + F.wave, NGW = F.G * NWAVES;
    for (int m = gw; m < MR + NMETA; m += NGW) {
        f32x4 v[16]; row_load_f32(m < MR ? x + (size_t)m * DM : meta + (size_t)(m - MR) * DM, F.lane, v);
        const float rstd = row_rstd(v);
        row_norm_store_bf16(U + (size_t)m * PU, F.lane, v, rstd, g0);
    }
    __syncthreads();
}
__device__ __forceinline__ void phase_post1(Frame& F, KP kp) {
    const float* x = karg<const float>(kp, A_X); const float* meta = karg<const float>(kp, A_META); float* out = karg<float>(kp, A_OUT);
    bf16* U = wsp<bf16>(kp, WS_U); const bf16* Y = wsp<bf16>(kp, WS_Y); unsigned char* U8 = wsp<unsigned char>(kp, WS_U8);
    gain_to_lds(F, karg<const float>(kp, A_G_FF1_POST), G0_OFF); gain_to_lds(F, karg<const float>(kp, A_G_MIX_PRE), G1_OFF); LDS_WAIT(); __syncthreads();
    const LAS f32x4* g0 = (const LAS f32x4*)(F.lds + G0_OFF); const LAS f32x4* g1 = (const LAS f32x4*)(F.lds + G1_OFF);
    const int gw = F.vcu * NWAVES + F.wave, NGW = F.G * NWAVES;
    for (int m = gw; m < MR + NMETA; m += NGW) {
        asm volatile("" ::: "memory");
        v2u y[16]; f32x4 h[16];
        row_load_bf16p(Y + (size_t)m * DM, F.lane, y);
        row_load_f32(m < MR ? x + (size_t)m * DM : meta + (size_t)(m - MR) * DM, F.lane, h);
        const float ry = 0.5f * row_rstd_p(y);
#pragma unroll
        for (int j = 0; j < 16; ++j) { const f32x4 gg = g0[F.lane + 64 * j]; h[j] = h[j] + unpack4(y[j]) * ry * gg; }
        if (m < MR) row_store_bf16((bf16*)out + (size_t)m * DM, F.lane, h);
        const float rh = row_rstd(h);
        if (GATES_F8 && m < MR) row_norm_store_both(U + (size_t)m * PU, U8 + (size_t)m * DM, F.lane, h, rh, g1);
        else row_norm_store_bf16(U + (size_t)m * PU, F.lane, h, rh, g1);
    }
    __syncthreads();
}
template <bool FINAL>
__device__ __forceinline__ void phase_post23(Frame& F, KP kp) {
    float* out = karg<float>(kp, A_OUT); bf16* U = wsp<bf16>(kp, WS_U); const bf16* Y = wsp<bf16>(kp, WS_Y); bf16* H2 = wsp<bf16>(kp, WS_MG);
    gain_to_lds(F, karg<const float>(kp, FINAL ? A_G_FF2_POST : A_G_MIX_POST), G0_OFF); if (!FINAL) gain_to_lds(F, karg<const float>(kp, A_G_FF2_PRE), G1_OFF); LDS_WAIT(); __syncthreads();
    const LAS f32x4* g0 = (const LAS f32x4*)(F.lds + G0_OFF); const LAS f32x4* g1 = (const LAS f32x4*)(F.lds + G1_OFF);
    const int gw = F.vcu * NWAVES + F.wave, NGW = F.G * NWAVES;
    for (int m = gw; m < MR; m += NGW) {
        asm volatile("" ::: "memory");
        v2u y[16]; f32x4 h[16];
        row_load_bf16p(Y + (size_t)m * DM, F.lane, y);
        { v2u hp[16]; row_load_bf16p((FINAL ? (const bf16*)H2 : (const bf16*)out) + (size_t)m * DM, F.lane, hp);
#pragma unroll
          for (int j = 0; j < 16; ++j) h[j] = unpack4(hp[j]); }
        const float ry = (FINAL ? 0.5f : 1.0f) * row_rstd_p(y);
#pragma unroll
        for (int j = 0; j < 16; ++j) { const f32x4 gg = g0[F.lane + 64 * j]; h[j] = h[j] + unpack4(y[j]) * ry * gg; }
        if (FINAL) row_store_f32(out + (size_t)m * DM, F.lane, h);
        else { row_store_bf16(H2 + (size_t)m * DM, F.lane, h); const float rh = row_rstd(h);
            row_norm_store_bf16(U + (size_t)m * PU, F.lane, h, rh, g1); }
    }
    __syncthreads();
}
__device__ __forceinline__ void phase_u8(Frame& F, KP kp) {
    const bf16* U = wsp<bf16>(kp, WS_U); unsigned char* U8 = wsp<unsigned char>(kp, WS_U8);
    const int gw = F.vcu * NWAVES + F.wave, NGW = F.G * NWAVES;
    for (int m = gw; m < MR; m += NGW) {
        v2u y[16]; row_load_bf16p(U + (size_t)m * PU, F.lane, y);
        GAS unsigned* o8 = (GAS unsigned*)(U8 + (size_t)m * DM) + F.lane;
#pragma unroll
        for (int j = 0; j < 16; ++j) { const f32x4 v = unpack4(y[j]) * pg8::F8_USCALE; o8[64 * j] = pg8::pack_fp8x4(v.x, v.y, v.z, v.w); }
    }
}
__device__ __forceinline__ void phase_scan(Frame& F, KP kp) {
    const float* b_forget = karg<const float>(kp, A_B_FORGET); const float* FLOG = wsp<float>(kp, WS_FLOG); float* KB = wsp<float>(kp, WS_KB); int* JLO = wsp<int>(kp, WS_JLO);
    const int gw = F.vcu * NWAVES + F.wave, NGW = F.G * NWAVES;
    for (int task = gw; task < NB * 16; task += NGW) {
        const int b = task >> 4, h = task & 15; const float bf = b_forget[h];
        float v[65];
        const int dbase = 65 * F.lane - 64, sel = MR + 16 - b * SEQ;
#pragma unroll
        for (int k = 0; k < 65; ++k) { const int d = dbase + k; const int row = d + b * SEQ + ((d >> 31) & sel);
            v[k] = FLOG[(size_t)(unsigned)row * 16 + h]; }
        float run = 0.f;
#pragma unroll
        for (int k = 0; k < 65; ++k) { const int e = 65 * F.lane + k; const float z = v[k] + bf;
            const float ez = __builtin_amdgcn_exp2f(-LOG2E * fabsf(z));
            const float ls = fminf(z, 0.f) - 0.6931471805599453f * __builtin_amdgcn_logf(1.0f + ez);
            const unsigned keep = ~(unsigned)((e - 48) >> 31);
            run += __uint_as_float(__float_as_uint(ls) & keep); v[k] = run; }
        float incl = run;
#pragma unroll
        for (int d = 1; d < 64; d <<= 1) { const float o = __shfl_up(incl, d); if (F.lane >= d) incl += o; }
        const float off = incl - run;
        float* kb = KB + (size_t)task * EKV + 65 * F.lane;
#pragma unroll
        for (int k = 0; k < 65; ++k) kb[k] = -ISCALE * (off + v[k]);
        asm volatile("s_waitcnt vmcnt(0)" ::: "memory");
        const float* kbrow = KB + (size_t)task * EKV;
        const float tend = __hip_atomic_load(kbrow + 64 * F.lane + 63, __ATOMIC_RELAXED, __HIP_MEMORY_SCOPE_AGENT);
        int* jlo = JLO + task * 16;
        const float q0l = __hip_atomic_load(kbrow + 64 + 256 * (F.lane & 15), __ATOMIC_RELAXED, __HIP_MEMORY_SCOPE_AGENT);
#pragma unroll
        for (int qb = 0; qb < 16; ++qb) {
            const float q0 = __builtin_amdgcn_readlane(q0l, qb);
            const unsigned long long keepm = __ballot(q0 - tend < SKIP_TH * ISCALE);
            int j = keepm ? __builtin_ctzll(keepm) : 0; j = (j > 4 * qb ? 4 * qb : j) & ~1;
            if (F.lane == 0) jlo[qb] = j;
        }
    }
}
template <bool PROBE_OUT> __device__ __forceinline__ void phase_diffnorm(Frame& F, KP kp) {
    const float* lq1 = karg<const float>(kp, A_LQ1); const float* lk1 = karg<const float>(kp, A_LK1); const float* lq2 = karg<const float>(kp, A_LQ2); const float* lk2 = karg<const float>(kp, A_LK2);
    const float* g_subln = karg<const float>(kp, A_G_SUBLN); bf16* AO = wsp<bf16>(kp, WS_AO);
    const int gw = F.vcu * NWAVES + F.wave, NGW = F.G * NWAVES;
    const float s1 = wave_sum(lq1[F.lane] * lk1[F.lane] + lq1[F.lane + 64] * lk1[F.lane + 64]);
    const float s2 = wave_sum(lq2[F.lane] * lk2[F.lane] + lq2[F.lane + 64] * lk2[F.lane + 64]);
    const float lam = expf(s1) - expf(s2) + LAMBDA_INIT;
    const int h = F.lane >> 3, sub = F.lane & 7;
    float gsub[32];
#pragma unroll
    for (int i = 0; i < 32; ++i) gsub[i] = g_subln[sub * 32 + i] * (1.0f - LAMBDA_INIT);
    for (int m = gw; m < MR; m += NGW) {
        const GAS v4u* p1 = (const GAS v4u*)(AO + (size_t)m * PAO + 2048 + h * 512 + sub * 32);
        const GAS v4u* p2 = (const GAS v4u*)(AO + (size_t)m * PAO + 2048 + h * 512 + 256 + sub * 32);
        float d[32]; float ss = 0.f;
#pragma unroll
        for (int q = 0; q < 4; ++q) { const v4u a = p1[q], b = p2[q];
            const unsigned aw[4] = {a.x, a.y, a.z, a.w}, bw[4] = {b.x, b.y, b.z, b.w};
#pragma unroll
            for (int i = 0; i < 4; ++i) { const float d0 = bflo(aw[i]) - lam * bflo(bw[i]), d1 = bfhi(aw[i]) - lam * bfhi(bw[i]); d[8 * q + 2 * i] = d0; d[8 * q + 2 * i + 1] = d1; ss += d0 * d0 + d1 * d1; } }
        ss += __shfl_xor(ss, 1); ss += __shfl_xor(ss, 2); ss += __shfl_xor(ss, 4);
        const float rstd = 1.0f / sqrtf(ss * (1.0f / 256.0f) + RMS_EPS);
        asm volatile("s_waitcnt vmcnt(0)" ::: "memory");
        GAS v4u* o = PROBE_OUT ? (GAS v4u*)(wsp<bf16>(kp, WS_MG) + (size_t)m * 4096 + h * 256 + sub * 32) : (GAS v4u*)(AO + (size_t)m * PAO + 2048 + h * 256 + sub * 32);
#pragma unroll
        for (int q = 0; q < 4; ++q) { v4u w;
            w.x = pk2(d[8 * q + 0] * rstd * gsub[8 * q + 0], d[8 * q + 1] * rstd * gsub[8 * q + 1]); w.y = pk2(d[8 * q + 2] * rstd * gsub[8 * q + 2], d[8 * q + 3] * rstd * gsub[8 * q + 3]);
            w.z = pk2(d[8 * q + 4] * rstd * gsub[8 * q + 4], d[8 * q + 5] * rstd * gsub[8 * q + 5]); w.w = pk2(d[8 * q + 6] * rstd * gsub[8 * q + 6], d[8 * q + 7] * rstd * gsub[8 * q + 7]);
            o[q] = w; }
    }
}
constexpr int est_nt(int vh, int qb) {
    const int ntabs = 4 * qb + 5;
    if (vh < 16) return ntabs < 17 ? ntabs : 17;
    const int h = (vh - 16) >> 2, W = 44 << (h + 1);
    int jlo = 64 + 256 * qb - W; jlo = jlo < 0 ? 0 : jlo / 64; jlo &= ~1;
    return ntabs - jlo;
}
struct ItemTab { unsigned short v[3072]; };
constexpr ItemTab make_items() {
    ItemTab t{}; int n = 0;
    for (int key = 65; key >= 1; --key)
        for (int vh = 0; vh < 48; ++vh) for (int qb = 0; qb < 16; ++qb) if (est_nt(vh, qb) == key)
            for (int b = 0; b < 4; ++b) t.v[n++] = (unsigned short)((b << 10) | (vh << 4) | qb);
    return t;
}
__device__ const ItemTab ITEMS = make_items();
template <int PROBE> __device__ __forceinline__ att::BlockRef attn_ref(const bf16* QKV, bf16* AO, const float* KB, const int* JLO, int idx) {
    const unsigned it = ITEMS.v[idx];
    const int b = it >> 10, vh = (it >> 4) & 63, qb = it & 15;
    att::BlockRef r; r.rowb = b * SEQ; r.P0 = 64 + 256 * qb; r.probe = PROBE == 2;
    const bf16* rowq = QKV + (size_t)(b * SEQ + 256 * qb) * PQKV; bf16* rowo = AO + (size_t)(b * SEQ + 256 * qb) * PAO;
    if (vh < 16) { const int h = vh; r.Q = rowq + h * 128; r.K = QKV + 4096 + h * 128; r.V = QKV + 6144 + h * 128; r.O = rowo + h * 128;
        r.kb = KB + (size_t)(b * 16 + h) * EKV; r.sl2 = 0.f; r.jlo = JLO[(b * 16 + h) * 16 + qb]; }
    else { const int dv = vh - 16, h = dv >> 2, c = (dv >> 1) & 1, jv = dv & 1;
        r.Q = rowq + 2048 + h * 256 + c * 128; r.K = QKV + 8192 + h * 256 + c * 128; r.V = QKV + 10240 + h * 256 + jv * 128;
        r.O = rowo + 2048 + h * 512 + c * 256 + jv * 128;
        r.kb = nullptr; r.sl2 = ISCALE * __builtin_amdgcn_exp2f(-(float)(h + 1));
        const int W = (int)SKIP_TH << (h + 1);
        int j = r.P0 - W; j = j < 0 ? 0 : j >> 6; r.jlo = j & ~1; }
    return r;
}
template <int PROBE> __device__ __forceinline__ void phase_attn(Frame& F, KP kp, char* lds) {
    constexpr int TOTAL = 3072;
    const bf16* QKV = wsp<bf16>(kp, WS_BIG); bf16* AO = wsp<bf16>(kp, WS_AO); const float* KB = wsp<float>(kp, WS_KB); const int* JLO = wsp<int>(kp, WS_JLO);
    unsigned* qhead = wsp<unsigned>(kp, WS_CTL) + CW_Q + (PROBE ? 64 : 0);
    volatile int* qs = (volatile int*)(lds + att::OFF_Q);
    if (F.tid == 0) { qs[0] = (int)__hip_atomic_fetch_add(qhead, 1u, __ATOMIC_RELAXED, __HIP_MEMORY_SCOPE_AGENT); qs[1] = (int)__hip_atomic_fetch_add(qhead, 1u, __ATOMIC_RELAXED, __HIP_MEMORY_SCOPE_AGENT); }
    __syncthreads();
    int icur = __builtin_amdgcn_readfirstlane(qs[0]), inxt = __builtin_amdgcn_readfirstlane(qs[1]);
    if (icur >= TOTAL) return;
    att::BlockRef cur = attn_ref<PROBE>(QKV, AO, KB, JLO, icur);
    att::Seam S;
    att::attn_prime(F.tid, cur, lds, S);
    for (;;) {
        unsigned claim = 0u; if (F.tid == 0) claim = __hip_atomic_fetch_add(qhead, 1u, __ATOMIC_RELAXED, __HIP_MEMORY_SCOPE_AGENT);
        const bool last = inxt >= TOTAL;
        const att::BlockRef nxt = last ? cur : attn_ref<PROBE>(QKV, AO, KB, JLO, inxt);
        att::attn_block(F.tid, cur, nxt, lds, S);
        if (last) break;
        if (F.tid == 0) qs[0] = (int)claim;
        __syncthreads();
        cur = nxt; inxt = __builtin_amdgcn_readfirstlane(qs[0]);
    }
}

#ifndef PH
#define PH 0xFFFFF
#endif
#ifndef DUP
#define DUP 0
#endif
#ifndef DUP_ROWS
#define DUP_ROWS 4096
#endif
#ifndef ATT_PROBE
#define ATT_PROBE 1
#endif
#ifndef WGM_DOWN
#define WGM_DOWN 2
#endif
#ifndef ALIGN_SWIGLU
#define ALIGN_SWIGLU 1
#endif
#ifndef FFN2_F8
#define FFN2_F8 1
#endif
#ifndef TR_BIG
#define TR_BIG 0
#endif
#ifndef WGM_BIG
#define WGM_BIG 8
#endif
struct Args { const float* in[24]; float* out; unsigned char* ws; };
__global__ void __launch_bounds__(NWAVES * 64, 2) mega_fwd(Args args) {
    extern __shared__ __attribute__((aligned(16))) unsigned char lds[];
    Frame F;
    F.lds = (LAS unsigned char*)lds;
    F.wave = __builtin_amdgcn_readfirstlane((int)threadIdx.x >> 6);
    F.G = gridDim.x; { const int bx = blockIdx.x; F.vcu = (F.G % 8 == 0) ? (bx % 8) * (F.G / 8) + bx / 8 : bx; }
    frame_refresh(F);
    for (int u = F.tid; u < (LDS_BYTES - LDSCTL_OFF) / 4; u += NWAVES * 64) ((LAS unsigned*)(F.lds + LDSCTL_OFF))[u] = 0u;
    __syncthreads();
    (void)xcd_barrier_post(wsp<unsigned>(kargs(), WS_CTL) + CW_BAR, (volatile LAS unsigned*)(F.lds + MISC_OFF) + 8, F.tid);
    if (args.ws == nullptr) return;
#define GRID_BAR() do { frame_refresh(F); XcdBarrier b_; b_.bar = wsp<unsigned>(kargs(), WS_CTL) + CW_BAR; b_.x = xb_xcc_id(); b_.st = (volatile LAS unsigned*)(F.lds + MISC_OFF) + 8; xcd_barrier(b_, F.tid); } while (0)
#define GEMM_PHASE(EPI) do { frame_refresh(F); pg8::gemm_phase<EPI, pg8::StaticOrder, true>(F.lds + RING_OFF, F.tid, g, S, E); } while (0)
#define GEMM_PHASE_SW(EPI) do { frame_refresh(F); pg8::gemm_phase<EPI, pg8::StaticOrder, (ALIGN_SWIGLU != 0)>(F.lds + RING_OFF, F.tid, g, S, E); } while (0)

#if PH & 1
    { KP kp = kargs(); frame_refresh(F);
      convert_ffn<3>(F, kp, A_W_GATE1, A_W_UP1, A_W_DOWN1);
      __syncthreads();
      phase_norm0(F, kp); }
#endif
#if DUP & 1
    GRID_BAR();
    { KP kp = kargs(); frame_refresh(F);
      convert_ffn<3>(F, kp, A_W_GATE1, A_W_UP1, A_W_DOWN1);
      __syncthreads();
      phase_norm0(F, kp); }
#endif
    GRID_BAR();
#if PH & 2
    { KP kp = kargs(); frame_refresh(F); SkGateUp T{wsp<bf16>(kp, WS_WGU), wsp<bf16>(kp, WS_U), wsp<bf16>(kp, WS_BIG)}; skinny16<2>(F, DM, DFF / 16, T); }
#if DUP & 2048
    { KP kp = kargs(); frame_refresh(F); SkGateUp T{wsp<bf16>(kp, WS_WGU), wsp<bf16>(kp, WS_U), wsp<bf16>(kp, WS_BIG)}; skinny16<2>(F, DM, DFF / 16, T); }
#endif
    { KP kp = kargs(); pg8::Gemm g{wsp<bf16>(kp, WS_U), wsp<bf16>(kp, WS_WGU), MR, NGU, DM, PU, DM}; pg8::StaticOrder S; S.init(MR, NGU, F.G, (int)blockIdx.x, WGM_BIG, TR_BIG);
      pg8::EpiSwiGLU E{wsp<bf16>(kp, WS_BIG), HID_PSTR}; GEMM_PHASE_SW(pg8::EpiSwiGLU); }
    { KP kp = kargs(); frame_refresh(F); convert_mixer_queue(F, kp); __syncthreads(); }
#endif
    GRID_BAR();
#if DUP & 65536
    { KP kp = kargs(); pg8::Gemm g{wsp<bf16>(kp, WS_BIG), wsp<bf16>(kp, WS_WGU), MR, DM, DM, DM, DM}; pg8::StaticOrder S; S.init(MR, DM, F.G, (int)blockIdx.x);
      pg8::EpiPlain E{wsp<bf16>(kp, WS_Y), DM}; GEMM_PHASE(pg8::EpiPlain); }
    GRID_BAR();
#endif
#if DUP & 262144
    { KP kp = kargs(); pg8::Gemm g{wsp<bf16>(kp, WS_BIG), wsp<bf16>(kp, WS_WGU), MR, DM, DM, DM, DM}; pg8::StaticOrder S; S.init(MR, DM, F.G, (int)blockIdx.x);
      pg8::EpiPlain E{wsp<bf16>(kp, WS_Y), DM}; GEMM_PHASE(pg8::EpiPlain); }
    GRID_BAR();
#endif
#if DUP & 131072
    { KP kp = kargs(); pg8::Gemm g{wsp<bf16>(kp, WS_U), wsp<bf16>(kp, WS_WGU), MR, DM, DM, PU, DM}; pg8::StaticOrder S; S.init(MR, DM, F.G, (int)blockIdx.x);
      pg8::EpiPlain E{wsp<bf16>(kp, WS_Y), DM}; GEMM_PHASE(pg8::EpiPlain); }
    GRID_BAR();
#endif
#if PH & 4
    { KP kp = kargs(); frame_refresh(F); SkDown T{wsp<bf16>(kp, WS_WD), wsp<bf16>(kp, WS_BIG), wsp<bf16>(kp, WS_Y)}; skinny16<1>(F, DFF, DM / 16, T); }
#if DUP & 2048
    { KP kp = kargs(); frame_refresh(F); SkDown T{wsp<bf16>(kp, WS_WD), wsp<bf16>(kp, WS_BIG), wsp<bf16>(kp, WS_Y)}; skinny16<1>(F, DFF, DM / 16, T); }
#endif
    { KP kp = kargs(); pg8::Gemm g{wsp<bf16>(kp, WS_BIG), wsp<bf16>(kp, WS_WD), MR, DM, DFF, 4096, 4096, 6, 6, HID_PSTR * 2, WD_PSTR * 2}; pg8::StaticOrder S; S.init(MR, DM, F.G, (int)blockIdx.x, WGM_DOWN);
      pg8::EpiPlain E{wsp<bf16>(kp, WS_Y), DM}; GEMM_PHASE(pg8::EpiPlain); }
#endif
#if DUP & 4
    GRID_BAR();
    { KP kp = kargs(); pg8::Gemm g{wsp<bf16>(kp, WS_BIG), wsp<bf16>(kp, WS_WD), DUP_ROWS, DM, DFF, 4096, 4096, 6, 6, HID_PSTR * 2, WD_PSTR * 2}; pg8::StaticOrder S; S.init(DUP_ROWS, DM, F.G, (int)blockIdx.x, WGM_DOWN);
      pg8::EpiPlain E{wsp<bf16>(kp, WS_Y), DM}; GEMM_PHASE(pg8::EpiPlain); }
    GRID_BAR();
    { KP kp = kargs(); pg8::Gemm g{wsp<bf16>(kp, WS_BIG), wsp<bf16>(kp, WS_WD), DUP_ROWS, DM, DFF, 4096, 4096, 6, 6, HID_PSTR * 2, WD_PSTR * 2}; pg8::StaticOrder S; S.init(DUP_ROWS, DM, F.G, (int)blockIdx.x, WGM_DOWN);
      pg8::EpiPlain E{wsp<bf16>(kp, WS_Y), DM}; GEMM_PHASE(pg8::EpiPlain); }
#endif
    GRID_BAR();
#if PH & 8
    { KP kp = kargs(); frame_refresh(F); phase_post1(F, kp); }
#endif
#if DUP & 16
    GRID_BAR(); GRID_BAR(); GRID_BAR(); GRID_BAR(); GRID_BAR(); GRID_BAR(); GRID_BAR(); GRID_BAR(); GRID_BAR(); GRID_BAR();
#endif
#if DUP & 8
    GRID_BAR();
    { KP kp = kargs(); frame_refresh(F); phase_post1(F, kp); }
#endif
    GRID_BAR();
#if PH & 16
    { KP kp = kargs(); frame_refresh(F); SkWin T{wsp<bf16>(kp, WS_WIN), wsp<bf16>(kp, WS_U), wsp<bf16>(kp, WS_BIG), wsp<float>(kp, WS_FLOG)}; skinny16<1>(F, DM, 1025 + 512, T); }
#if DUP & 2048
    { KP kp = kargs(); frame_refresh(F); SkWin T{wsp<bf16>(kp, WS_WIN), wsp<bf16>(kp, WS_U), wsp<bf16>(kp, WS_BIG), wsp<float>(kp, WS_FLOG)}; skinny16<1>(F, DM, 1025 + 512, T); }
#endif
#if GATES_F8
    { KP kp = kargs(); pg8::Gemm g{wsp<bf16>(kp, WS_U), wsp<bf16>(kp, WS_WIN), MR, 12288, DM, PU, DM}; pg8::StaticOrder S; S.init(MR, 12288, F.G, (int)blockIdx.x, WGM_BIG, TR_BIG);
      pg8::EpiWin E{wsp<bf16>(kp, WS_BIG), wsp<bf16>(kp, WS_GATES)}; GEMM_PHASE(pg8::EpiWin); }
    { KP kp = kargs(); pg8::Gemm g{wsp<bf16>(kp, WS_U8), wsp<bf16>(kp, WS_WIN8), MR, 8192, DM / 2, 2048, 2048}; pg8::StaticOrder S; S.init(MR, 8192, F.G, (int)blockIdx.x, WGM_BIG, TR_BIG);
      pg8::EpiPlain E{wsp<bf16>(kp, WS_GATES), 8192, 1.0f / (pg8::F8_USCALE * pg8::F8_WINSCALE)};
      frame_refresh(F); pg8::gemm_phase<pg8::EpiPlain, pg8::StaticOrder, true, pg8::MidNone, true>(F.lds + RING_OFF, F.tid, g, S, E); }
#else
    { KP kp = kargs(); pg8::Gemm g{wsp<bf16>(kp, WS_U), wsp<bf16>(kp, WS_WIN), MR, 20480, DM, PU, DM}; pg8::StaticOrder S; S.init(MR, 20480, F.G, (int)blockIdx.x, WGM_BIG, TR_BIG);
      pg8::EpiWin E{wsp<bf16>(kp, WS_BIG), wsp<bf16>(kp, WS_GATES)}; GEMM_PHASE(pg8::EpiWin); }
#endif
#endif
#if DUP & 128
    GRID_BAR();
    { KP kp = kargs(); pg8::Gemm g{wsp<bf16>(kp, WS_U), wsp<bf16>(kp, WS_WIN), MR, 20480, DM, PU, DM}; pg8::StaticOrder S; S.init(MR, 20480, F.G, (int)blockIdx.x, WGM_BIG, TR_BIG);
      pg8::EpiWin E{wsp<bf16>(kp, WS_BIG), wsp<bf16>(kp, WS_GATES)}; GEMM_PHASE(pg8::EpiWin); }
#endif
    GRID_BAR();
#if PH & 32
    { KP kp = kargs(); frame_refresh(F); phase_scan(F, kp); }
#endif
#if DUP & 32
    GRID_BAR();
    { KP kp = kargs(); frame_refresh(F); phase_scan(F, kp); }
#endif
    GRID_BAR();
#if PH & 64
#if DUP & 64
    { KP kp = kargs(); frame_refresh(F); phase_attn<ATT_PROBE>(F, kp, (char*)lds + RING_OFF); }
    GRID_BAR();
#endif
    { KP kp = kargs(); frame_refresh(F); phase_attn<0>(F, kp, (char*)lds + RING_OFF); }
#endif
    GRID_BAR();
#if PH & 128
#if DUP & 8192
    { KP kp = kargs(); frame_refresh(F); phase_diffnorm<true>(F, kp); }
    GRID_BAR();
#endif
    { KP kp = kargs(); frame_refresh(F); phase_diffnorm<false>(F, kp); }
#endif
    GRID_BAR();
#if PH & 256
    { KP kp = kargs(); pg8::Gemm g{wsp<bf16>(kp, WS_AO), wsp<bf16>(kp, WS_WO), MR, DM, 4096, PAO, 4096}; pg8::StaticOrder S; S.init(MR, DM, F.G, (int)blockIdx.x);
      pg8::EpiGateOut E{wsp<bf16>(kp, WS_MG), wsp<bf16>(kp, WS_GATES)}; pg8::MidGate MH{32, wsp<bf16>(kp, WS_GATES)};
      frame_refresh(F); pg8::gemm_phase<pg8::EpiGateOut, pg8::StaticOrder, true, pg8::MidGate>(F.lds + RING_OFF, F.tid, g, S, E, MH); }
#endif
#if DUP & 256
    GRID_BAR();
    { KP kp = kargs(); pg8::Gemm g{wsp<bf16>(kp, WS_AO), wsp<bf16>(kp, WS_WO), MR, DM, 4096, PAO, 4096}; pg8::StaticOrder S; S.init(MR, DM, F.G, (int)blockIdx.x);
      pg8::EpiGateOut E{wsp<bf16>(kp, WS_MG), wsp<bf16>(kp, WS_GATES)}; pg8::MidGate MH{32, wsp<bf16>(kp, WS_GATES)};
      frame_refresh(F); pg8::gemm_phase<pg8::EpiGateOut, pg8::StaticOrder, true, pg8::MidGate>(F.lds + RING_OFF, F.tid, g, S, E, MH); }
#endif
    GRID_BAR();
#if PH & 1024
    { KP kp = kargs(); pg8::Gemm g{wsp<bf16>(kp, WS_MG), wsp<bf16>(kp, WS_WOUT), MR, DM, DM, DM, DM}; pg8::StaticOrder S; S.init(MR, DM, F.G, (int)blockIdx.x);
      pg8::EpiPlain E{wsp<bf16>(kp, WS_Y), DM}; GEMM_PHASE(pg8::EpiPlain); }
    { KP kp = kargs(); frame_refresh(F); convert_ffn<GU_F8 ? 5 : 1>(F, kp, A_W_GATE2, A_W_UP2, A_W_DOWN2); __syncthreads(); }
#endif
#if DUP & 1024
    GRID_BAR();
    { KP kp = kargs(); pg8::Gemm g{wsp<bf16>(kp, WS_MG), wsp<bf16>(kp, WS_WOUT), MR, DM, DM, DM, DM}; pg8::StaticOrder S; S.init(MR, DM, F.G, (int)blockIdx.x);
      pg8::EpiPlain E{wsp<bf16>(kp, WS_Y), DM}; GEMM_PHASE(pg8::EpiPlain); }
    { KP kp = kargs(); frame_refresh(F); convert_ffn<GU_F8 ? 5 : 1>(F, kp, A_W_GATE2, A_W_UP2, A_W_DOWN2); __syncthreads(); }
#endif
    GRID_BAR();
#if PH & 2048
    { KP kp = kargs(); frame_refresh(F); phase_post23<false>(F, kp); }
#endif
    GRID_BAR();
#if PH & 4096
#if FFN2_F8 && GU_F8
    { KP kp = kargs(); frame_refresh(F); phase_u8(F, kp); }
    GRID_BAR();
    { KP kp = kargs(); pg8::Gemm g{wsp<bf16>(kp, WS_U), wsp<bf16>(kp, WS_WGU), MR, GU8_ROW0, DM, PU, DM}; pg8::StaticOrder S; S.init(MR, GU8_ROW0, F.G, (int)blockIdx.x, WGM_BIG, TR_BIG);
      pg8::EpiSwiGLU8 E{wsp<unsigned char>(kp, WS_BIG), (size_t)MT * 4096}; GEMM_PHASE_SW(pg8::EpiSwiGLU8); }
    { KP kp = kargs(); pg8::Gemm g{wsp<bf16>(kp, WS_U8), wsp<bf16>(kp, WS_WGU8), MR, GU8_TILES * 256, DM / 2, 2048, 2048}; pg8::StaticOrder S; S.init(MR, GU8_TILES * 256, F.G, (int)blockIdx.x, WGM_BIG, TR_BIG);
      pg8::EpiSwiGLU8 E{wsp<unsigned char>(kp, WS_BIG), (size_t)MT * 4096, 86 - GU8_TILES, 1.0f / (pg8::F8_USCALE * pg8::F8_WINSCALE)};
      frame_refresh(F); pg8::gemm_phase<pg8::EpiSwiGLU8, pg8::StaticOrder, true, pg8::MidNone, true>(F.lds + RING_OFF, F.tid, g, S, E); }
    { KP kp = kargs(); frame_refresh(F); convert_down_queue8(F, kp, A_W_DOWN2, CW_CQ2); __syncthreads(); }
#elif FFN2_F8
    { KP kp = kargs(); pg8::Gemm g{wsp<bf16>(kp, WS_U), wsp<bf16>(kp, WS_WGU), MR, NGU, DM, PU, DM}; pg8::StaticOrder S; S.init(MR, NGU, F.G, (int)blockIdx.x, WGM_BIG, TR_BIG);
      pg8::EpiSwiGLU8 E{wsp<unsigned char>(kp, WS_BIG), (size_t)MT * 4096}; GEMM_PHASE_SW(pg8::EpiSwiGLU8); }
    { KP kp = kargs(); frame_refresh(F); convert_down_queue8(F, kp, A_W_DOWN2, CW_CQ2); __syncthreads(); }
#else
    { KP kp = kargs(); pg8::Gemm g{wsp<bf16>(kp, WS_U), wsp<bf16>(kp, WS_WGU), MR, NGU, DM, PU, DM}; pg8::StaticOrder S; S.init(MR, NGU, F.G, (int)blockIdx.x, WGM_BIG, TR_BIG);
      pg8::EpiSwiGLU E{wsp<bf16>(kp, WS_BIG), HID_PSTR}; GEMM_PHASE_SW(pg8::EpiSwiGLU); }
    { KP kp = kargs(); frame_refresh(F); convert_down_queue(F, kp, A_W_DOWN2, CW_CQ2); __syncthreads(); }
#endif
#endif
#if DUP & 4096
    GRID_BAR();
    { KP kp = kargs(); pg8::Gemm g{wsp<bf16>(kp, WS_U), wsp<bf16>(kp, WS_WGU), MR, NGU, DM, PU, DM}; pg8::StaticOrder S; S.init(MR, NGU, F.G, (int)blockIdx.x, WGM_BIG, TR_BIG);
      pg8::EpiSwiGLU E{wsp<bf16>(kp, WS_BIG), HID_PSTR}; GEMM_PHASE_SW(pg8::EpiSwiGLU); }
#endif
    GRID_BAR();
#if PH & 8192
#if FFN2_F8
    { KP kp = kargs(); pg8::Gemm g{wsp<bf16>(kp, WS_BIG), wsp<bf16>(kp, WS_WD), MR, DM, DFF / 2, 2048, 2048, 5, 5, (size_t)MT * 4096, WD_PSTR}; pg8::StaticOrder S; S.init(MR, DM, F.G, (int)blockIdx.x, WGM_DOWN);
      pg8::EpiPlain E{wsp<bf16>(kp, WS_Y), DM, 1.0f / (pg8::F8_HSCALE * pg8::F8_WSCALE)};
      frame_refresh(F); pg8::gemm_phase<pg8::EpiPlain, pg8::StaticOrder, true, pg8::MidNone, true>(F.lds + RING_OFF, F.tid, g, S, E); }
#else
    { KP kp = kargs(); pg8::Gemm g{wsp<bf16>(kp, WS_BIG), wsp<bf16>(kp, WS_WD), MR, DM, DFF, 4096, 4096, 6, 6, HID_PSTR * 2, WD_PSTR * 2}; pg8::StaticOrder S; S.init(MR, DM, F.G, (int)blockIdx.x, WGM_DOWN);
      pg8::EpiPlain E{wsp<bf16>(kp, WS_Y), DM}; GEMM_PHASE(pg8::EpiPlain); }
#endif
#endif
    GRID_BAR();
#if PH & 16384
    { KP kp = kargs(); frame_refresh(F); phase_post23<true>(F, kp); }
#endif
#undef GRID_BAR
#undef GEMM_PHASE
#undef GEMM_PHASE_SW
}

extern "C" void kernel_launch(void* const* d_in, const int* in_sizes, int n_in, void* d_out, int out_size, void* d_ws, size_t ws_size, hipStream_t stream) {
    static int grid = 0;
    if (grid == 0) {
        if (n_in != 24 || in_sizes[0] != MR * DM || out_size != MR * DM || ws_size < WS_END) { fprintf(stderr, "kernel_launch: shape/workspace mismatch (n_in %d, in0 %d, out %d, ws %zu, need %zu)\n", n_in, n_in > 0 ? in_sizes[0] : -1, out_size, ws_size, (size_t)WS_END); grid = -1; return; }
        int dev = 0, cus = 0;
        if (hipGetDevice(&dev) != hipSuccess || hipDeviceGetAttribute(&cus, hipDeviceAttributeMultiprocessorCount, dev) != hipSuccess) { grid = -1; return; }
        if (hipFuncSetAttribute((const void*)mega_fwd, hipFuncAttributeMaxDynamicSharedMemorySize, LDS_BYTES) != hipSuccess) { fprintf(stderr, "kernel_launch: hipFuncSetAttribute failed\n"); grid = -1; return; }
        int per_cu = 0;
        if (hipOccupancyMaxActiveBlocksPerMultiprocessor(&per_cu, (const void*)mega_fwd, NWAVES * 64, LDS_BYTES) != hipSuccess || per_cu < 1) { fprintf(stderr, "kernel_launch: occupancy query reports %d\n", per_cu); }
        (void)hipGetLastError();
        grid = cus;
    }
    if (grid < 0) return;
    if (hipMemsetAsync((char*)d_ws + WS_CTL, 0, CTL_ZERO_BYTES, stream) != hipSuccess) return;
    Args a{};
    for (int i = 0; i < 24; ++i) a.in[i] = (const float*)d_in[i];
    a.out = (float*)d_out; a.ws = (unsigned char*)d_ws;
    hipLaunchKernelGGL(mega_fwd, dim3(grid), dim3(NWAVES * 64), LDS_BYTES, stream, a);
}
```

Before: 10.12 ms.

## Fold RMSNorm gains into weights and apply row scales in GEMM epilogues

Pre-norm RMS gain vectors are multiplied into the transposed weight copies during conversion. The per-row rsqrt normalisation factor is stored to a small workspace array, prefetched into LDS per tile, and applied in the GEMM epilogues. This drops the separate normalised-activation scaling work, so the post/norm phases only need to emit unscaled activations plus row scales. The phase schedule is also consolidated by removing the debug/dup/PH conditional paths. In exchange it adds an extra LDS prefetch per tile and changes where rounding happens, since bf16/fp8 quantisation now applies to unnormalised inputs.

```diff
diff --git a/kernel.hip b/kernel.hip
--- a/kernel.hip
+++ b/kernel.hip
@@ -43,9 +43,9 @@
 __device__ __forceinline__ float bf_hi(unsigned w) { return __uint_as_float(w & 0xffff0000u); }
 
 struct EpiPlain {
-    static constexpr bool PERM = true, AFTER_DRAIN = false;
+    static constexpr bool PERM = true, AFTER_DRAIN = false, ROWSCALE = false;
     bf16_t* O; int ldc; float scale = 1.0f;
-    __device__ __forceinline__ void operator()(const f32x4 (&acc)[2][2][4][2], const Unit& u, int wr, int wc, int fr, int fq) const {
+    __device__ __forceinline__ void operator()(const f32x4 (&acc)[2][2][4][2], const Unit& u, int wr, int wc, int fr, int fq, const PG8_LAS float*) const {
         const int row0 = u.pm * BM + wr * 64 + fr; const int col0 = u.pn * BM + wc * 32 + 8 * fq;
 #pragma unroll
         for (int ai = 0; ai < 2; ++ai)
@@ -57,16 +57,31 @@
                     *(u32x4*)(rowp + bj * HALF) = w; } }
     }
 };
+struct EpiPlainRS {
+    static constexpr bool PERM = true, AFTER_DRAIN = false, ROWSCALE = true;
+    bf16_t* O; int ldc; float scale; const float* rs;
+    __device__ __forceinline__ void operator()(const f32x4 (&acc)[2][2][4][2], const Unit& u, int wr, int wc, int fr, int fq, const PG8_LAS float* rsl) const {
+        const int row0 = u.pm * BM + wr * 64 + fr; const int col0 = u.pn * BM + wc * 32 + 8 * fq;
+#pragma unroll
+        for (int ai = 0; ai < 2; ++ai)
+#pragma unroll
+            for (int m = 0; m < 4; ++m) { bf16_t* rowp = O + (size_t)(row0 + ai * HALF + m * 16) * ldc + col0; const float r = rsl[wr * 64 + ai * HALF + m * 16 + fr] * scale;
+#pragma unroll
+                for (int bj = 0; bj < 2; ++bj) { const f32x4 v0 = acc[ai][bj][m][0] * r, v1 = acc[ai][bj][m][1] * r;
+                    u32x4 w; w.x = cvt_pk_bf16(v0[0], v0[1]); w.y = cvt_pk_bf16(v0[2], v0[3]); w.z = cvt_pk_bf16(v1[0], v1[1]); w.w = cvt_pk_bf16(v1[2], v1[3]);
+                    *(u32x4*)(rowp + bj * HALF) = w; } }
+    }
+};
 struct EpiSwiGLU {
-    static constexpr bool PERM = true, AFTER_DRAIN = false;
-    bf16_t* O; size_t pstr;
-    __device__ __forceinline__ void operator()(const f32x4 (&acc)[2][2][4][2], const Unit& u, int wr, int wc, int fr, int fq) const {
+    static constexpr bool PERM = true, AFTER_DRAIN = false, ROWSCALE = true;
+    bf16_t* O; size_t pstr; const float* rs;
+    __device__ __forceinline__ void operator()(const f32x4 (&acc)[2][2][4][2], const Unit& u, int wr, int wc, int fr, int fq, const PG8_LAS float* rsl) const {
         const int row0 = u.pm * BM + wr * 64 + fr; const int col0 = ((u.pn * HALF) & 4095) + wc * 32 + 8 * fq; bf16_t* Op = O + (size_t)(u.pn >> 5) * pstr;
 #pragma unroll
         for (int ai = 0; ai < 2; ++ai)
 #pragma unroll
-            for (int m = 0; m < 4; ++m) { bf16_t* rowp = Op + (size_t)(row0 + ai * HALF + m * 16) * 4096 + col0;
-                const f32x4 g0 = acc[ai][0][m][0], g1 = acc[ai][0][m][1], u0 = acc[ai][1][m][0], u1 = acc[ai][1][m][1];
+            for (int m = 0; m < 4; ++m) { bf16_t* rowp = Op + (size_t)(row0 + ai * HALF + m * 16) * 4096 + col0; const float r = rsl[wr * 64 + ai * HALF + m * 16 + fr];
+                const f32x4 g0 = acc[ai][0][m][0] * r, g1 = acc[ai][0][m][1] * r, u0 = acc[ai][1][m][0] * r, u1 = acc[ai][1][m][1] * r;
                 f32x4 h0, h1;
 #pragma unroll
                 for (int i = 0; i < 4; ++i) { h0[i] = g0[i] * sigm(g0[i]) * u0[i]; h1[i] = g1[i] * sigm(g1[i]) * u1[i]; }
@@ -79,16 +94,16 @@
     a = __builtin_fminf(__builtin_fmaxf(a, -F8_MAX), F8_MAX); b = __builtin_fminf(__builtin_fmaxf(b, -F8_MAX), F8_MAX); c = __builtin_fminf(__builtin_fmaxf(c, -F8_MAX), F8_MAX); d = __builtin_fminf(__builtin_fmaxf(d, -F8_MAX), F8_MAX);
     int w = 0; w = __builtin_amdgcn_cvt_pk_fp8_f32(a, b, w, false); w = __builtin_amdgcn_cvt_pk_fp8_f32(c, d, w, true); return (unsigned)w; }
 struct EpiSwiGLU8 {
-    static constexpr bool PERM = true, AFTER_DRAIN = false;
-    unsigned char* O; size_t pstr; int pn_off = 0; float ascale = 1.0f;
-    __device__ __forceinline__ void operator()(const f32x4 (&acc)[2][2][4][2], const Unit& u, int wr, int wc, int fr, int fq) const {
+    static constexpr bool PERM = true, AFTER_DRAIN = false, ROWSCALE = true;
+    unsigned char* O; size_t pstr; const float* rs; int pn_off = 0; float ascale = 1.0f;
+    __device__ __forceinline__ void operator()(const f32x4 (&acc)[2][2][4][2], const Unit& u, int wr, int wc, int fr, int fq, const PG8_LAS float* rsl) const {
         const int pn = u.pn + pn_off;
         const int row0 = u.pm * BM + wr * 64 + fr; const int col0 = ((pn * HALF) & 4095) + wc * 32 + 8 * fq; unsigned char* Op = O + (size_t)(pn >> 5) * pstr;
 #pragma unroll
         for (int ai = 0; ai < 2; ++ai)
 #pragma unroll
-            for (int m = 0; m < 4; ++m) { unsigned char* rowp = Op + (size_t)(row0 + ai * HALF + m * 16) * 4096 + col0;
-                const f32x4 g0 = acc[ai][0][m][0] * ascale, g1 = acc[ai][0][m][1] * ascale, u0 = acc[ai][1][m][0] * ascale, u1 = acc[ai][1][m][1] * ascale;
+            for (int m = 0; m < 4; ++m) { unsigned char* rowp = Op + (size_t)(row0 + ai * HALF + m * 16) * 4096 + col0; const float r = rsl[wr * 64 + ai * HALF + m * 16 + fr] * ascale;
+                const f32x4 g0 = acc[ai][0][m][0] * r, g1 = acc[ai][0][m][1] * r, u0 = acc[ai][1][m][0] * r, u1 = acc[ai][1][m][1] * r;
                 f32x4 h0, h1;
 #pragma unroll
                 for (int i = 0; i < 4; ++i) { h0[i] = g0[i] * sigm(g0[i]) * u0[i] * F8_HSCALE; h1[i] = g1[i] * sigm(g1[i]) * u1[i] * F8_HSCALE; }
@@ -98,9 +113,9 @@
     }
 };
 struct EpiWin {
-    static constexpr bool PERM = true, AFTER_DRAIN = false;
-    bf16_t* QKV; bf16_t* GATES;
-    __device__ __forceinline__ void operator()(const f32x4 (&acc)[2][2][4][2], const Unit& u, int wr, int wc, int fr, int fq) const {
+    static constexpr bool PERM = true, AFTER_DRAIN = false, ROWSCALE = true;
+    bf16_t* QKV; bf16_t* GATES; const float* rs;
+    __device__ __forceinline__ void operator()(const f32x4 (&acc)[2][2][4][2], const Unit& u, int wr, int wc, int fr, int fq, const PG8_LAS float* rsl) const {
         const int row0 = u.pm * BM + wr * 64 + fr;
         bf16_t* base; int ldc, colt;
         if (u.pn < 48) { base = QKV; ldc = 12288; colt = u.pn * BM; } else { base = GATES; ldc = 8192; colt = (u.pn - 48) * BM; }
@@ -108,9 +123,9 @@
 #pragma unroll
         for (int ai = 0; ai < 2; ++ai)
 #pragma unroll
-            for (int m = 0; m < 4; ++m) { bf16_t* rowp = base + (size_t)(row0 + ai * HALF + m * 16) * ldc + col0;
-#pragma unroll
-                for (int bj = 0; bj < 2; ++bj) { const f32x4 v0 = acc[ai][bj][m][0], v1 = acc[ai][bj][m][1];
+            for (int m = 0; m < 4; ++m) { bf16_t* rowp = base + (size_t)(row0 + ai * HALF + m * 16) * ldc + col0; const float r = rsl[wr * 64 + ai * HALF + m * 16 + fr];
+#pragma unroll
+                for (int bj = 0; bj < 2; ++bj) { const f32x4 v0 = acc[ai][bj][m][0] * r, v1 = acc[ai][bj][m][1] * r;
                     u32x4 w; w.x = cvt_pk_bf16(v0[0], v0[1]); w.y = cvt_pk_bf16(v0[2], v0[3]); w.z = cvt_pk_bf16(v1[0], v1[1]); w.w = cvt_pk_bf16(v1[2], v1[3]);
                     if (EPI_NT) __builtin_nontemporal_store(w, (u32x4*)(rowp + bj * HALF)); else *(u32x4*)(rowp + bj * HALF) = w; } }
     }
@@ -139,9 +154,9 @@
     }
 };
 struct EpiGateOut {
-    static constexpr bool PERM = true, AFTER_DRAIN = false;
+    static constexpr bool PERM = true, AFTER_DRAIN = false, ROWSCALE = false;
     bf16_t* O; const bf16_t* G;
-    __device__ __forceinline__ void operator()(const f32x4 (&acc)[2][2][4][2], const Unit& u, int wr, int wc, int fr, int fq) const {
+    __device__ __forceinline__ void operator()(const f32x4 (&acc)[2][2][4][2], const Unit& u, int wr, int wc, int fr, int fq, const PG8_LAS float*) const {
         const int row0 = u.pm * BM + wr * 64 + fr; const int col0 = u.pn * BM + wc * 32 + 8 * fq;
 #pragma unroll
         for (int ai = 0; ai < 2; ++ai)
@@ -190,6 +205,9 @@
 #define PG8_SCHED __builtin_amdgcn_sched_barrier(0)
     Unit cur, nxt; int ui = 0;
     if (!S.next(0, cur)) return;
+    constexpr int RSL_OFF = STAGE_BYTES; int rpar = 0;
+#define PG8_RSPF(uu, par) do { if constexpr (Epi::ROWSCALE) { if (wid == 0) __builtin_amdgcn_global_load_lds((const unsigned*)(E.rs + (size_t)(uu).pm * BM + lane * 4), (PG8_LAS unsigned*)(lds + RSL_OFF + (par) * 1024), 16, 0, 0); } } while (0)
+    PG8_RSPF(cur, 0);
     f32x4 acc[2][2][4][2];
 #pragma unroll
     for (int a = 0; a < 2; ++a)
@@ -218,7 +236,7 @@
             const char* a2 = last ? nA : cA + (size_t)(t2 >> g.pshA) * g.pstrA + (size_t)(t2 & ((1 << g.pshA) - 1)) * kstep;
             const char* b2 = last ? nB : cB + (size_t)(t2 >> g.pshB) * g.pstrB + (size_t)(t2 & ((1 << g.pshB) - 1)) * kstep;
             const char* a3 = a2 + kstep; const char* b3 = b2 + kstep;
-            if (last && has_next) S.a_ready(nxt);
+            if (last && has_next) { S.a_ready(nxt); PG8_RSPF(nxt, rpar ^ 1); }
             if constexpr (Mid::ON) { if (t == MH.tmid) MH(acc, cur, wr, wc, fr, fq); }
             PG8_LDB(B0, 0, 0); PG8_LDB(B1, 0, 1); PG8_SCHED; PG8_LDA(At, 0, 0); PG8_STAGE(PG8_SA(1, 1), a1 + hstepA, voffA);
             PG8_WAIT_V(8); PG8_WAIT_L(0); PG8_BAR; PG8_MMA(0, 0, At, B0); PG8_MMA(0, 1, At, B1); PG8_BAR; PG8_SCHED;
@@ -235,7 +253,7 @@
                                                    "+v"(acc[0][1][0][0]), "+v"(acc[0][1][0][1]), "+v"(acc[0][1][1][0]), "+v"(acc[0][1][1][1]), "+v"(acc[0][1][2][0]), "+v"(acc[0][1][2][1]), "+v"(acc[0][1][3][0]), "+v"(acc[0][1][3][1]) :: "memory");
             asm volatile("" : "+v"(acc[1][0][0][0]), "+v"(acc[1][0][0][1]), "+v"(acc[1][0][1][0]), "+v"(acc[1][0][1][1]), "+v"(acc[1][0][2][0]), "+v"(acc[1][0][2][1]), "+v"(acc[1][0][3][0]), "+v"(acc[1][0][3][1]),
                               "+v"(acc[1][1][0][0]), "+v"(acc[1][1][0][1]), "+v"(acc[1][1][1][0]), "+v"(acc[1][1][1][1]), "+v"(acc[1][1][2][0]), "+v"(acc[1][1][2][1]), "+v"(acc[1][1][3][0]), "+v"(acc[1][1][3][1]) :: "memory"); }
-        E(acc, cur, wr, wc, fr, fq); S.done(cur);
+        E(acc, cur, wr, wc, fr, fq, (const PG8_LAS float*)(lds + RSL_OFF + rpar * 1024)); S.done(cur); rpar ^= 1;
         if (!has_next) break;
 #pragma unroll
         for (int a = 0; a < 2; ++a)
@@ -261,6 +279,7 @@
 #undef PG8_WAIT_L
 #undef PG8_BAR
 #undef PG8_SCHED
+#undef PG8_RSPF
 }
 }
 #ifndef ATT_PRIO
@@ -504,6 +523,7 @@
 constexpr size_t WS_KB = 1 * MiB;
 constexpr size_t WS_FLOG = 3 * MiB;
 constexpr size_t WS_JLO = 5 * MiB;
+constexpr size_t WS_RS0 = 6 * MiB, WS_RS1 = WS_RS0 + 128 * 1024, WS_RS2 = WS_RS1 + 128 * 1024;
 constexpr size_t WS_WGU = 8 * MiB;
 constexpr size_t WS_WD = 180 * MiB;
 constexpr size_t WS_P = WS_WGU;
@@ -637,31 +657,35 @@
     for (int o = 1; o < 64; o <<= 1) v += __shfl_xor(v, o);
     return v;
 }
-__device__ __forceinline__ void tr_item(const float* W, int N, int k0, int ns, bf16* WT, size_t ldt, int nd, int kd, LAS float* scr, int lane) {
+__device__ __forceinline__ void tr_item(const float* W, int N, int k0, int ns, bf16* WT, size_t ldt, int nd, int kd, LAS float* scr, int lane, const float* gk = nullptr) {
+    const int c = lane & 7;
+    f32x4 ga = (f32x4){1.f, 1.f, 1.f, 1.f}, gb = ga;
+    if (gk) { ga = *(const GAS f32x4*)(gk + k0 + 8 * c); gb = *(const GAS f32x4*)(gk + k0 + 8 * c + 4); }
 #pragma unroll 8
     for (int i = 0; i < 32; ++i) { const int kk = 2 * i + (lane >> 5); scr[kk * 33 + (lane & 31)] = W[(size_t)(k0 + kk) * N + ns + (lane & 31)]; }
     LDS_WAIT(); asm volatile("" ::: "memory");
-    const int c = lane & 7;
 #pragma unroll
     for (int j = 0; j < 4; ++j) { const int n = (lane >> 3) + 8 * j; const LAS float* s = scr + (8 * c) * 33 + n;
-        v4u o; o.x = pk2(s[0 * 33], s[1 * 33]); o.y = pk2(s[2 * 33], s[3 * 33]); o.z = pk2(s[4 * 33], s[5 * 33]); o.w = pk2(s[6 * 33], s[7 * 33]);
+        v4u o; o.x = pk2(s[0 * 33] * ga.x, s[1 * 33] * ga.y); o.y = pk2(s[2 * 33] * ga.z, s[3 * 33] * ga.w); o.z = pk2(s[4 * 33] * gb.x, s[5 * 33] * gb.y); o.w = pk2(s[6 * 33] * gb.z, s[7 * 33] * gb.w);
         *(GAS v4u*)(WT + (size_t)(nd + n) * ldt + kd + 8 * c) = o; }
     LDS_WAIT(); asm volatile("" ::: "memory");
 }
-__device__ __forceinline__ void tr_item8(const float* W, int N, int k0, int ns, unsigned char* WT8, size_t ldt, int nd, int kd, LAS float* scr, int lane, float sc) {
+__device__ __forceinline__ void tr_item8(const float* W, int N, int k0, int ns, unsigned char* WT8, size_t ldt, int nd, int kd, LAS float* scr, int lane, float sc, const float* gk = nullptr) {
+    const int c = lane & 7;
+    f32x4 ga = (f32x4){sc, sc, sc, sc}, gb = ga;
+    if (gk) { ga = *(const GAS f32x4*)(gk + k0 + 8 * c) * sc; gb = *(const GAS f32x4*)(gk + k0 + 8 * c + 4) * sc; }
 #pragma unroll 8
     for (int i = 0; i < 32; ++i) { const int kk = 2 * i + (lane >> 5); scr[kk * 33 + (lane & 31)] = W[(size_t)(k0 + kk) * N + ns + (lane & 31)]; }
     LDS_WAIT(); asm volatile("" ::: "memory");
-    const int c = lane & 7;
 #pragma unroll
     for (int j = 0; j < 4; ++j) { const int n = (lane >> 3) + 8 * j; const LAS float* s = scr + (8 * c) * 33 + n;
-        v2u o; o.x = pg8::pack_fp8x4(s[0 * 33] * sc, s[1 * 33] * sc, s[2 * 33] * sc, s[3 * 33] * sc); o.y = pg8::pack_fp8x4(s[4 * 33] * sc, s[5 * 33] * sc, s[6 * 33] * sc, s[7 * 33] * sc);
+        v2u o; o.x = pg8::pack_fp8x4(s[0 * 33] * ga.x, s[1 * 33] * ga.y, s[2 * 33] * ga.z, s[3 * 33] * ga.w); o.y = pg8::pack_fp8x4(s[4 * 33] * gb.x, s[5 * 33] * gb.y, s[6 * 33] * gb.z, s[7 * 33] * gb.w);
         *(GAS v2u*)(WT8 + (size_t)(nd + n) * ldt + kd + 8 * c) = o; }
     LDS_WAIT(); asm volatile("" ::: "memory");
 }
 template <int WHICH  >
-__device__ __forceinline__ void convert_ffn(Frame& F, KP kp, int a_gate, int a_up, int a_down) {
-    unsigned char* WGU8 = wsp<unsigned char>(kp, WS_WGU8);
+__device__ __forceinline__ void convert_ffn(Frame& F, KP kp, int a_gate, int a_up, int a_down, int a_gain) {
+    unsigned char* WGU8 = wsp<unsigned char>(kp, WS_WGU8); const float* gk = karg<const float>(kp, a_gain);
     const float* wg = karg<const float>(kp, a_gate); const float* wu = karg<const float>(kp, a_up); const float* wd = karg<const float>(kp, a_down);
     bf16* WGU = wsp<bf16>(kp, WS_WGU); bf16* WD = wsp<bf16>(kp, WS_WD);
     LAS float* scr = (LAS float*)(F.lds + RING_OFF + F.wave * 16384);
@@ -671,8 +695,8 @@
     constexpr int LO = (WHICH & 1) ? 0 : I_GU, HI = (WHICH & 2) ? I_GU + I_D : I_GU;
     for (int it = LO + gw; it < HI; it += NGW) {
         if (it < I_GU) { const int kb = it / NBG, nb = it % NBG, pn = nb >> 3, w8 = nb & 7;
-            if ((WHICH & 4) && 32 * nb >= GU8_ROW0) tr_item8(w8 < 4 ? wg : wu, DFF, 64 * kb, 128 * pn + 32 * (w8 & 3), WGU8, 4096, 32 * nb - GU8_ROW0, 64 * kb, scr, F.lane, pg8::F8_WINSCALE);
-            else tr_item(w8 < 4 ? wg : wu, DFF, 64 * kb, 128 * pn + 32 * (w8 & 3), WGU, DM, 32 * nb, 64 * kb, scr, F.lane); }
+            if ((WHICH & 4) && 32 * nb >= GU8_ROW0) tr_item8(w8 < 4 ? wg : wu, DFF, 64 * kb, 128 * pn + 32 * (w8 & 3), WGU8, 4096, 32 * nb - GU8_ROW0, 64 * kb, scr, F.lane, pg8::F8_WINSCALE, gk);
+            else tr_item(w8 < 4 ? wg : wu, DFF, 64 * kb, 128 * pn + 32 * (w8 & 3), WGU, DM, 32 * nb, 64 * kb, scr, F.lane, gk); }
         else { const int r = it - I_GU, kb = r / (DM / 32), nb = r % (DM / 32);
             tr_item(wd, DM, 64 * kb, 32 * nb, WD + (size_t)(kb >> 6) * WD_PSTR, 4096, 32 * nb, (64 * kb) & 4095, scr, F.lane); }
     }
@@ -717,7 +741,7 @@
 __device__ __forceinline__ void convert_mixer_queue(Frame& F, KP kp) {
     const float* w_in = karg<const float>(kp, A_W_IN); const float* w_o_fox = karg<const float>(kp, A_W_O_FOX); const float* w_o_diff = karg<const float>(kp, A_W_O_DIFF); const float* w_out = karg<const float>(kp, A_W_OUT);
     bf16* WIN = wsp<bf16>(kp, WS_WIN); bf16* WO = wsp<bf16>(kp, WS_WO); bf16* WOUT = wsp<bf16>(kp, WS_WOUT); unsigned char* WIN8 = wsp<unsigned char>(kp, WS_WIN8);
-    unsigned* qhead = wsp<unsigned>(kp, WS_CTL) + CW_CQ;
+    unsigned* qhead = wsp<unsigned>(kp, WS_CTL) + CW_CQ; const float* gk = karg<const float>(kp, A_G_MIX_PRE);
     LAS float* scr = (LAS float*)(F.lds + RING_OFF + F.wave * 16384);
     constexpr int NBI = 641;
     constexpr int I_IN = (DM / 64) * NBI, I_OF = (2048 / 64) * (DM / 32), I_OUT = (DM / 64) * (DM / 32), TOTAL = I_IN + 2 * I_OF + I_OUT, CHUNK = 16;
@@ -729,8 +753,8 @@
         for (int it = (int)base; it < end; ++it) {
             int r = it;
             if (r < I_IN) { const int kb = r / NBI, nb = r % NBI, nd = 32 * nb;
-                if (GATES_F8 && nd >= 12288 && nd < 20480) tr_item8(w_in, 20496, 64 * kb, win_src_col(nd), WIN8, 4096, nd - 12288, 64 * kb, scr, F.lane, pg8::F8_WINSCALE);
-                else tr_item(w_in, 20496, 64 * kb, win_src_col(nd), WIN, DM, nd, 64 * kb, scr, F.lane);
+                if (GATES_F8 && nd >= 12288 && nd < 20480) tr_item8(w_in, 20496, 64 * kb, win_src_col(nd), WIN8, 4096, nd - 12288, 64 * kb, scr, F.lane, pg8::F8_WINSCALE, gk);
+                else tr_item(w_in, 20496, 64 * kb, win_src_col(nd), WIN, DM, nd, 64 * kb, scr, F.lane, gk);
                 continue; } r -= I_IN;
             if (r < I_OF) { const int kb = r / (DM / 32), nb = r % (DM / 32); tr_item(w_o_fox, DM, 64 * kb, 32 * nb, WO, 4096, 32 * nb, 64 * kb, scr, F.lane); continue; } r -= I_OF;
             if (r < I_OF) { const int kb = r / (DM / 32), nb = r % (DM / 32); tr_item(w_o_diff, DM, 64 * kb, 32 * nb, WO, 4096, 32 * nb, 2048 + 64 * kb, scr, F.lane); continue; } r -= I_OF;
@@ -781,6 +805,12 @@
     for (int j = 0; j < 16; ++j) { const f32x4 gg = g[lane + 64 * j]; const float a = v[j].x * rstd * gg.x, b = v[j].y * rstd * gg.y, c = v[j].z * rstd * gg.z, d = v[j].w * rstd * gg.w;
         v2u w; w.x = pk2(a, b); w.y = pk2(c, d); o[64 * j] = w;
         o8[64 * j] = pg8::pack_fp8x4(a * pg8::F8_USCALE, b * pg8::F8_USCALE, c * pg8::F8_USCALE, d * pg8::F8_USCALE); }
+}
+__device__ __forceinline__ void row_store_bf16_fp8(bf16* orow, unsigned char* o8row, int lane, const f32x4 (&v)[16]) {
+    GAS v2u* o = (GAS v2u*)orow + lane; GAS unsigned* o8 = (GAS unsigned*)o8row + lane;
+#pragma unroll
+    for (int j = 0; j < 16; ++j) { v2u w; w.x = pk2(v[j].x, v[j].y); w.y = pk2(v[j].z, v[j].w); o[64 * j] = w;
+        o8[64 * j] = pg8::pack_fp8x4(v[j].x * pg8::F8_USCALE, v[j].y * pg8::F8_USCALE, v[j].z * pg8::F8_USCALE, v[j].w * pg8::F8_USCALE); }
 }
 __device__ __forceinline__ void row_norm_store_bf16(bf16* orow, int lane, const f32x4 (&v)[16], float rstd, const LAS f32x4* g) {
     GAS v2u* o = (GAS v2u*)orow + lane;
@@ -828,11 +858,12 @@
 __device__ __forceinline__ float sigm_f(float x) { return __builtin_amdgcn_rcpf(1.0f + __builtin_amdgcn_exp2f(-LOG2E * x)); }
 constexpr size_t HID_PSTR = (size_t)MT * 4096;
 struct SkGateUp {
-    const bf16* WGU; const bf16* U; bf16* HID;
+    const bf16* WGU; const bf16* U; bf16* HID; const float* rs;
     __device__ __forceinline__ unsigned ykoff(unsigned k) const { return k; }
     __device__ __forceinline__ unsigned xkoff(unsigned k) const { return k; }
     __device__ __forceinline__ void ptrs(int t, const bf16* (&xp)[2], const bf16*& yp, int& ldx, int& ldy) const { xp[0] = WGU + (size_t)(256 * (t >> 3) + 16 * (t & 7)) * DM; xp[1] = xp[0] + (size_t)128 * DM; yp = U + (size_t)MR * PU; ldx = DM; ldy = PU; }
-    __device__ __forceinline__ void store(int t, int fr, int fq, const f32x4 (&v)[2]) const {
+    __device__ __forceinline__ void store(int t, int fr, int fq, const f32x4 (&vv)[2]) const {
+        const float r = rs[MR + fr]; const f32x4 v[2] = {vv[0] * r, vv[1] * r};
         v2u w; w.x = pk2(v[0][0] * sigm_f(v[0][0]) * v[1][0], v[0][1] * sigm_f(v[0][1]) * v[1][1]); w.y = pk2(v[0][2] * sigm_f(v[0][2]) * v[1][2], v[0][3] * sigm_f(v[0][3]) * v[1][3]);
         const int c = 16 * t + 4 * fq; *(GAS v2u*)(HID + (size_t)(c >> 12) * HID_PSTR + (size_t)(MR + fr) * 4096 + (c & 4095)) = w; }
 };
@@ -845,81 +876,53 @@
         v2u w; w.x = pk2(v[0][0], v[0][1]); w.y = pk2(v[0][2], v[0][3]); *(GAS v2u*)(Y + (size_t)(MR + fr) * DM + 16 * t + 4 * fq) = w; }
 };
 struct SkWin {
-    const bf16* WIN; const bf16* U; bf16* QKV; float* FLOG;
+    const bf16* WIN; const bf16* U; bf16* QKV; float* FLOG; const float* rs;
     __device__ __forceinline__ unsigned ykoff(unsigned k) const { return k; }
     __device__ __forceinline__ unsigned xkoff(unsigned k) const { return k; }
     __device__ __forceinline__ void ptrs(int t, const bf16* (&xp)[1], const bf16*& yp, int& ldx, int& ldy) const { ldx = DM; ldy = PU;
         if (t < 1025) { xp[0] = WIN + (size_t)20480 * DM; yp = U + (size_t)(16 * t) * PU; } else { xp[0] = WIN + (size_t)(4096 + 16 * (t - 1025)) * DM; yp = U + (size_t)MR * PU; } }
-    __device__ __forceinline__ void store(int t, int fr, int fq, const f32x4 (&v)[1]) const {
+    __device__ __forceinline__ void store(int t, int fr, int fq, const f32x4 (&vv)[1]) const {
+        const f32x4 v[1] = {vv[0] * rs[t < 1025 ? 16 * t + fr : MR + fr]};
         if (t < 1025) { *(GAS f32x4*)(FLOG + (size_t)(16 * t + fr) * 16 + 4 * fq) = v[0]; }
         else { v2u w; w.x = pk2(v[0][0], v[0][1]); w.y = pk2(v[0][2], v[0][3]); *(GAS v2u*)(QKV + (size_t)(MR + fr) * PQKV + 4096 + 16 * (t - 1025) + 4 * fq) = w; } }
 };
 constexpr int G0_OFF = 0, G1_OFF = 16384;
 
 __device__ __forceinline__ void phase_norm0(Frame& F, KP kp) {
-    const float* x = karg<const float>(kp, A_X); const float* meta = karg<const float>(kp, A_META); bf16* U = wsp<bf16>(kp, WS_U);
-    gain_to_lds(F, karg<const float>(kp, A_G_FF1_PRE), G0_OFF); LDS_WAIT(); __syncthreads();
-    const LAS f32x4* g0 = (const LAS f32x4*)(F.lds + G0_OFF);
+    const float* x = karg<const float>(kp, A_X); const float* meta = karg<const float>(kp, A_META); bf16* U = wsp<bf16>(kp, WS_U); float* RS = wsp<float>(kp, WS_RS0);
     const int gw = F.vcu * NWAVES + F.wave, NGW = F.G * NWAVES;
     for (int m = gw; m < MR + NMETA; m += NGW) {
         f32x4 v[16]; row_load_f32(m < MR ? x + (size_t)m * DM : meta + (size_t)(m - MR) * DM, F.lane, v);
         const float rstd = row_rstd(v);
-        row_norm_store_bf16(U + (size_t)m * PU, F.lane, v, rstd, g0);
+        row_store_bf16(U + (size_t)m * PU, F.lane, v);
+        if (F.lane == 0) RS[m] = rstd;
     }
     __syncthreads();
 }
-__device__ __forceinline__ void phase_post1(Frame& F, KP kp) {
-    const float* x = karg<const float>(kp, A_X); const float* meta = karg<const float>(kp, A_META); float* out = karg<float>(kp, A_OUT);
-    bf16* U = wsp<bf16>(kp, WS_U); const bf16* Y = wsp<bf16>(kp, WS_Y); unsigned char* U8 = wsp<unsigned char>(kp, WS_U8);
-    gain_to_lds(F, karg<const float>(kp, A_G_FF1_POST), G0_OFF); gain_to_lds(F, karg<const float>(kp, A_G_MIX_PRE), G1_OFF); LDS_WAIT(); __syncthreads();
-    const LAS f32x4* g0 = (const LAS f32x4*)(F.lds + G0_OFF); const LAS f32x4* g1 = (const LAS f32x4*)(F.lds + G1_OFF);
+template <int STEP>
+__device__ __forceinline__ void phase_post(Frame& F, KP kp) {
+    float* out = karg<float>(kp, A_OUT); bf16* U = wsp<bf16>(kp, WS_U); const bf16* Y = wsp<bf16>(kp, WS_Y); unsigned char* U8 = wsp<unsigned char>(kp, WS_U8);
+    float* RS = wsp<float>(kp, STEP == 1 ? WS_RS1 : WS_RS2);
+    gain_to_lds(F, karg<const float>(kp, STEP == 1 ? A_G_FF1_POST : STEP == 2 ? A_G_MIX_POST : A_G_FF2_POST), G0_OFF); LDS_WAIT(); __syncthreads();
+    const LAS f32x4* g0 = (const LAS f32x4*)(F.lds + G0_OFF);
     const int gw = F.vcu * NWAVES + F.wave, NGW = F.G * NWAVES;
-    for (int m = gw; m < MR + NMETA; m += NGW) {
+    for (int m = gw; m < (STEP == 1 ? MR + NMETA : MR); m += NGW) {
         asm volatile("" ::: "memory");
         v2u y[16]; f32x4 h[16];
         row_load_bf16p(Y + (size_t)m * DM, F.lane, y);
-        row_load_f32(m < MR ? x + (size_t)m * DM : meta + (size_t)(m - MR) * DM, F.lane, h);
-        const float ry = 0.5f * row_rstd_p(y);
+        { v2u hp[16]; row_load_bf16p(U + (size_t)m * PU, F.lane, hp);
+#pragma unroll
+          for (int j = 0; j < 16; ++j) h[j] = unpack4(hp[j]); }
+        const float ry = (STEP == 2 ? 1.0f : 0.5f) * row_rstd_p(y);
 #pragma unroll
         for (int j = 0; j < 16; ++j) { const f32x4 gg = g0[F.lane + 64 * j]; h[j] = h[j] + unpack4(y[j]) * ry * gg; }
-        if (m < MR) row_store_bf16((bf16*)out + (size_t)m * DM, F.lane, h);
-        const float rh = row_rstd(h);
-        if (GATES_F8 && m < MR) row_norm_store_both(U + (size_t)m * PU, U8 + (size_t)m * DM, F.lane, h, rh, g1);
-        else row_norm_store_bf16(U + (size_t)m * PU, F.lane, h, rh, g1);
+        if (STEP == 3) row_store_f32(out + (size_t)m * DM, F.lane, h);
+        else { const float rh = row_rstd(h);
+            asm volatile("s_waitcnt vmcnt(0)" ::: "memory");
+            if (m < MR) row_store_bf16_fp8(U + (size_t)m * PU, U8 + (size_t)m * DM, F.lane, h); else row_store_bf16(U + (size_t)m * PU, F.lane, h);
+            if (F.lane == 0) RS[m] = rh; }
     }
     __syncthreads();
-}
-template <bool FINAL>
-__device__ __forceinline__ void phase_post23(Frame& F, KP kp) {
-    float* out = karg<float>(kp, A_OUT); bf16* U = wsp<bf16>(kp, WS_U); const bf16* Y = wsp<bf16>(kp, WS_Y); bf16* H2 = wsp<bf16>(kp, WS_MG);
-    gain_to_lds(F, karg<const float>(kp, FINAL ? A_G_FF2_POST : A_G_MIX_POST), G0_OFF); if (!FINAL) gain_to_lds(F, karg<const float>(kp, A_G_FF2_PRE), G1_OFF); LDS_WAIT(); __syncthreads();
-    const LAS f32x4* g0 = (const LAS f32x4*)(F.lds + G0_OFF); const LAS f32x4* g1 = (const LAS f32x4*)(F.lds + G1_OFF);
-    const int gw = F.vcu * NWAVES + F.wave, NGW = F.G * NWAVES;
-    for (int m = gw; m < MR; m += NGW) {
-        asm volatile("" ::: "memory");
-        v2u y[16]; f32x4 h[16];
-        row_load_bf16p(Y + (size_t)m * DM, F.lane, y);
-        { v2u hp[16]; row_load_bf16p((FINAL ? (const bf16*)H2 : (const bf16*)out) + (size_t)m * DM, F.lane, hp);
-#pragma unroll
-          for (int j = 0; j < 16; ++j) h[j] = unpack4(hp[j]); }
-        const float ry = (FINAL ? 0.5f : 1.0f) * row_rstd_p(y);
-#pragma unroll
-        for (int j = 0; j < 16; ++j) { const f32x4 gg = g0[F.lane + 64 * j]; h[j] = h[j] + unpack4(y[j]) * ry * gg; }
-        if (FINAL) row_store_f32(out + (size_t)m * DM, F.lane, h);
-        else { row_store_bf16(H2 + (size_t)m * DM, F.lane, h); const float rh = row_rstd(h);
-            row_norm_store_bf16(U + (size_t)m * PU, F.lane, h, rh, g1); }
-    }
-    __syncthreads();
-}
-__device__ __forceinline__ void phase_u8(Frame& F, KP kp) {
-    const bf16* U = wsp<bf16>(kp, WS_U); unsigned char* U8 = wsp<unsigned char>(kp, WS_U8);
-    const int gw = F.vcu * NWAVES + F.wave, NGW = F.G * NWAVES;
-    for (int m = gw; m < MR; m += NGW) {
-        v2u y[16]; row_load_bf16p(U + (size_t)m * PU, F.lane, y);
-        GAS unsigned* o8 = (GAS unsigned*)(U8 + (size_t)m * DM) + F.lane;
-#pragma unroll
-        for (int j = 0; j < 16; ++j) { const f32x4 v = unpack4(y[j]) * pg8::F8_USCALE; o8[64 * j] = pg8::pack_fp8x4(v.x, v.y, v.z, v.w); }
-    }
 }
 __device__ __forceinline__ void phase_scan(Frame& F, KP kp) {
     const float* b_forget = karg<const float>(kp, A_B_FORGET); const float* FLOG = wsp<float>(kp, WS_FLOG); float* KB = wsp<float>(kp, WS_KB); int* JLO = wsp<int>(kp, WS_JLO);
@@ -1088,187 +1091,57 @@
 #define GEMM_PHASE(EPI) do { frame_refresh(F); pg8::gemm_phase<EPI, pg8::StaticOrder, true>(F.lds + RING_OFF, F.tid, g, S, E); } while (0)
 #define GEMM_PHASE_SW(EPI) do { frame_refresh(F); pg8::gemm_phase<EPI, pg8::StaticOrder, (ALIGN_SWIGLU != 0)>(F.lds + RING_OFF, F.tid, g, S, E); } while (0)
 
-#if PH & 1
     { KP kp = kargs(); frame_refresh(F);
-      convert_ffn<3>(F, kp, A_W_GATE1, A_W_UP1, A_W_DOWN1);
+      convert_ffn<3>(F, kp, A_W_GATE1, A_W_UP1, A_W_DOWN1, A_G_FF1_PRE);
       __syncthreads();
       phase_norm0(F, kp); }
-#endif
-#if DUP & 1
-    GRID_BAR();
-    { KP kp = kargs(); frame_refresh(F);
-      convert_ffn<3>(F, kp, A_W_GATE1, A_W_UP1, A_W_DOWN1);
-      __syncthreads();
-      phase_norm0(F, kp); }
-#endif
-    GRID_BAR();
-#if PH & 2
-    { KP kp = kargs(); frame_refresh(F); SkGateUp T{wsp<bf16>(kp, WS_WGU), wsp<bf16>(kp, WS_U), wsp<bf16>(kp, WS_BIG)}; skinny16<2>(F, DM, DFF / 16, T); }
-#if DUP & 2048
-    { KP kp = kargs(); frame_refresh(F); SkGateUp T{wsp<bf16>(kp, WS_WGU), wsp<bf16>(kp, WS_U), wsp<bf16>(kp, WS_BIG)}; skinny16<2>(F, DM, DFF / 16, T); }
-#endif
+    GRID_BAR();
+    { KP kp = kargs(); frame_refresh(F); SkGateUp T{wsp<bf16>(kp, WS_WGU), wsp<bf16>(kp, WS_U), wsp<bf16>(kp, WS_BIG), wsp<float>(kp, WS_RS0)}; skinny16<2>(F, DM, DFF / 16, T); }
     { KP kp = kargs(); pg8::Gemm g{wsp<bf16>(kp, WS_U), wsp<bf16>(kp, WS_WGU), MR, NGU, DM, PU, DM}; pg8::StaticOrder S; S.init(MR, NGU, F.G, (int)blockIdx.x, WGM_BIG, TR_BIG);
-      pg8::EpiSwiGLU E{wsp<bf16>(kp, WS_BIG), HID_PSTR}; GEMM_PHASE_SW(pg8::EpiSwiGLU); }
+      pg8::EpiSwiGLU E{wsp<bf16>(kp, WS_BIG), HID_PSTR, wsp<float>(kp, WS_RS0)}; GEMM_PHASE_SW(pg8::EpiSwiGLU); }
     { KP kp = kargs(); frame_refresh(F); convert_mixer_queue(F, kp); __syncthreads(); }
-#endif
-    GRID_BAR();
-#if DUP & 65536
-    { KP kp = kargs(); pg8::Gemm g{wsp<bf16>(kp, WS_BIG), wsp<bf16>(kp, WS_WGU), MR, DM, DM, DM, DM}; pg8::StaticOrder S; S.init(MR, DM, F.G, (int)blockIdx.x);
-      pg8::EpiPlain E{wsp<bf16>(kp, WS_Y), DM}; GEMM_PHASE(pg8::EpiPlain); }
-    GRID_BAR();
-#endif
-#if DUP & 262144
-    { KP kp = kargs(); pg8::Gemm g{wsp<bf16>(kp, WS_BIG), wsp<bf16>(kp, WS_WGU), MR, DM, DM, DM, DM}; pg8::StaticOrder S; S.init(MR, DM, F.G, (int)blockIdx.x);
-      pg8::EpiPlain E{wsp<bf16>(kp, WS_Y), DM}; GEMM_PHASE(pg8::EpiPlain); }
-    GRID_BAR();
-#endif
-#if DUP & 131072
-    { KP kp = kargs(); pg8::Gemm g{wsp<bf16>(kp, WS_U), wsp<bf16>(kp, WS_WGU), MR, DM, DM, PU, DM}; pg8::StaticOrder S; S.init(MR, DM, F.G, (int)blockIdx.x);
-      pg8::EpiPlain E{wsp<bf16>(kp, WS_Y), DM}; GEMM_PHASE(pg8::EpiPlain); }
-    GRID_BAR();
-#endif
-#if PH & 4
+    GRID_BAR();
     { KP kp = kargs(); frame_refresh(F); SkDown T{wsp<bf16>(kp, WS_WD), wsp<bf16>(kp, WS_BIG), wsp<bf16>(kp, WS_Y)}; skinny16<1>(F, DFF, DM / 16, T); }
-#if DUP & 2048
-    { KP kp = kargs(); frame_refresh(F); SkDown T{wsp<bf16>(kp, WS_WD), wsp<bf16>(kp, WS_BIG), wsp<bf16>(kp, WS_Y)}; skinny16<1>(F, DFF, DM / 16, T); }
-#endif
     { KP kp = kargs(); pg8::Gemm g{wsp<bf16>(kp, WS_BIG), wsp<bf16>(kp, WS_WD), MR, DM, DFF, 4096, 4096, 6, 6, HID_PSTR * 2, WD_PSTR * 2}; pg8::StaticOrder S; S.init(MR, DM, F.G, (int)blockIdx.x, WGM_DOWN);
       pg8::EpiPlain E{wsp<bf16>(kp, WS_Y), DM}; GEMM_PHASE(pg8::EpiPlain); }
-#endif
-#if DUP & 4
-    GRID_BAR();
-    { KP kp = kargs(); pg8::Gemm g{wsp<bf16>(kp, WS_BIG), wsp<bf16>(kp, WS_WD), DUP_ROWS, DM, DFF, 4096, 4096, 6, 6, HID_PSTR * 2, WD_PSTR * 2}; pg8::StaticOrder S; S.init(DUP_ROWS, DM, F.G, (int)blockIdx.x, WGM_DOWN);
-      pg8::EpiPlain E{wsp<bf16>(kp, WS_Y), DM}; GEMM_PHASE(pg8::EpiPlain); }
-    GRID_BAR();
-    { KP kp = kargs(); pg8::Gemm g{wsp<bf16>(kp, WS_BIG), wsp<bf16>(kp, WS_WD), DUP_ROWS, DM, DFF, 4096, 4096, 6, 6, HID_PSTR * 2, WD_PSTR * 2}; pg8::StaticOrder S; S.init(DUP_ROWS, DM, F.G, (int)blockIdx.x, WGM_DOWN);
-      pg8::EpiPlain E{wsp<bf16>(kp, WS_Y), DM}; GEMM_PHASE(pg8::EpiPlain); }
-#endif
-    GRID_BAR();
-#if PH & 8
-    { KP kp = kargs(); frame_refresh(F); phase_post1(F, kp); }
-#endif
-#if DUP & 16
-    GRID_BAR(); GRID_BAR(); GRID_BAR(); GRID_BAR(); GRID_BAR(); GRID_BAR(); GRID_BAR(); GRID_BAR(); GRID_BAR(); GRID_BAR();
-#endif
-#if DUP & 8
-    GRID_BAR();
-    { KP kp = kargs(); frame_refresh(F); phase_post1(F, kp); }
-#endif
-    GRID_BAR();
-#if PH & 16
-    { KP kp = kargs(); frame_refresh(F); SkWin T{wsp<bf16>(kp, WS_WIN), wsp<bf16>(kp, WS_U), wsp<bf16>(kp, WS_BIG), wsp<float>(kp, WS_FLOG)}; skinny16<1>(F, DM, 1025 + 512, T); }
-#if DUP & 2048
-    { KP kp = kargs(); frame_refresh(F); SkWin T{wsp<bf16>(kp, WS_WIN), wsp<bf16>(kp, WS_U), wsp<bf16>(kp, WS_BIG), wsp<float>(kp, WS_FLOG)}; skinny16<1>(F, DM, 1025 + 512, T); }
-#endif
-#if GATES_F8
+    GRID_BAR();
+    { KP kp = kargs(); frame_refresh(F); phase_post<1>(F, kp); }
+    GRID_BAR();
+    { KP kp = kargs(); frame_refresh(F); SkWin T{wsp<bf16>(kp, WS_WIN), wsp<bf16>(kp, WS_U), wsp<bf16>(kp, WS_BIG), wsp<float>(kp, WS_FLOG), wsp<float>(kp, WS_RS1)}; skinny16<1>(F, DM, 1025 + 512, T); }
     { KP kp = kargs(); pg8::Gemm g{wsp<bf16>(kp, WS_U), wsp<bf16>(kp, WS_WIN), MR, 12288, DM, PU, DM}; pg8::StaticOrder S; S.init(MR, 12288, F.G, (int)blockIdx.x, WGM_BIG, TR_BIG);
-      pg8::EpiWin E{wsp<bf16>(kp, WS_BIG), wsp<bf16>(kp, WS_GATES)}; GEMM_PHASE(pg8::EpiWin); }
+      pg8::EpiWin E{wsp<bf16>(kp, WS_BIG), wsp<bf16>(kp, WS_GATES), wsp<float>(kp, WS_RS1)}; GEMM_PHASE(pg8::EpiWin); }
     { KP kp = kargs(); pg8::Gemm g{wsp<bf16>(kp, WS_U8), wsp<bf16>(kp, WS_WIN8), MR, 8192, DM / 2, 2048, 2048}; pg8::StaticOrder S; S.init(MR, 8192, F.G, (int)blockIdx.x, WGM_BIG, TR_BIG);
-      pg8::EpiPlain E{wsp<bf16>(kp, WS_GATES), 8192, 1.0f / (pg8::F8_USCALE * pg8::F8_WINSCALE)};
-      frame_refresh(F); pg8::gemm_phase<pg8::EpiPlain, pg8::StaticOrder, true, pg8::MidNone, true>(F.lds + RING_OFF, F.tid, g, S, E); }
-#else
-    { KP kp = kargs(); pg8::Gemm g{wsp<bf16>(kp, WS_U), wsp<bf16>(kp, WS_WIN), MR, 20480, DM, PU, DM}; pg8::StaticOrder S; S.init(MR, 20480, F.G, (int)blockIdx.x, WGM_BIG, TR_BIG);
-      pg8::EpiWin E{wsp<bf16>(kp, WS_BIG), wsp<bf16>(kp, WS_GATES)}; GEMM_PHASE(pg8::EpiWin); }
-#endif
-#endif
-#if DUP & 128
-    GRID_BAR();
-    { KP kp = kargs(); pg8::Gemm g{wsp<bf16>(kp, WS_U), wsp<bf16>(kp, WS_WIN), MR, 20480, DM, PU, DM}; pg8::StaticOrder S; S.init(MR, 20480, F.G, (int)blockIdx.x, WGM_BIG, TR_BIG);
-      pg8::EpiWin E{wsp<bf16>(kp, WS_BIG), wsp<bf16>(kp, WS_GATES)}; GEMM_PHASE(pg8::EpiWin); }
-#endif
-    GRID_BAR();
-#if PH & 32
+      pg8::EpiPlainRS E{wsp<bf16>(kp, WS_GATES), 8192, 1.0f / (pg8::F8_USCALE * pg8::F8_WINSCALE), wsp<float>(kp, WS_RS1)};
+      frame_refresh(F); pg8::gemm_phase<pg8::EpiPlainRS, pg8::StaticOrder, true, pg8::MidNone, true>(F.lds + RING_OFF, F.tid, g, S, E); }
+    GRID_BAR();
     { KP kp = kargs(); frame_refresh(F); phase_scan(F, kp); }
-#endif
-#if DUP & 32
-    GRID_BAR();
-    { KP kp = kargs(); frame_refresh(F); phase_scan(F, kp); }
-#endif
-    GRID_BAR();
-#if PH & 64
-#if DUP & 64
-    { KP kp = kargs(); frame_refresh(F); phase_attn<ATT_PROBE>(F, kp, (char*)lds + RING_OFF); }
-    GRID_BAR();
-#endif
+    GRID_BAR();
     { KP kp = kargs(); frame_refresh(F); phase_attn<0>(F, kp, (char*)lds + RING_OFF); }
-#endif
-    GRID_BAR();
-#if PH & 128
-#if DUP & 8192
-    { KP kp = kargs(); frame_refresh(F); phase_diffnorm<true>(F, kp); }
-    GRID_BAR();
-#endif
+    GRID_BAR();
     { KP kp = kargs(); frame_refresh(F); phase_diffnorm<false>(F, kp); }
-#endif
-    GRID_BAR();
-#if PH & 256
+    GRID_BAR();
     { KP kp = kargs(); pg8::Gemm g{wsp<bf16>(kp, WS_AO), wsp<bf16>(kp, WS_WO), MR, DM, 4096, PAO, 4096}; pg8::StaticOrder S; S.init(MR, DM, F.G, (int)blockIdx.x);
       pg8::EpiGateOut E{wsp<bf16>(kp, WS_MG), wsp<bf16>(kp, WS_GATES)}; pg8::MidGate MH{32, wsp<bf16>(kp, WS_GATES)};
       frame_refresh(F); pg8::gemm_phase<pg8::EpiGateOut, pg8::StaticOrder, true, pg8::MidGate>(F.lds + RING_OFF, F.tid, g, S, E, MH); }
-#endif
-#if DUP & 256
-    GRID_BAR();
-    { KP kp = kargs(); pg8::Gemm g{wsp<bf16>(kp, WS_AO), wsp<bf16>(kp, WS_WO), MR, DM, 4096, PAO, 4096}; pg8::StaticOrder S; S.init(MR, DM, F.G, (int)blockIdx.x);
-      pg8::EpiGateOut E{wsp<bf16>(kp, WS_MG), wsp<bf16>(kp, WS_GATES)}; pg8::MidGate MH{32, wsp<bf16>(kp, WS_GATES)};
-      frame_refresh(F); pg8::gemm_phase<pg8::EpiGateOut, pg8::StaticOrder, true, pg8::MidGate>(F.lds + RING_OFF, F.tid, g, S, E, MH); }
-#endif
-    GRID_BAR();
-#if PH & 1024
+    GRID_BAR();
     { KP kp = kargs(); pg8::Gemm g{wsp<bf16>(kp, WS_MG), wsp<bf16>(kp, WS_WOUT), MR, DM, DM, DM, DM}; pg8::StaticOrder S; S.init(MR, DM, F.G, (int)blockIdx.x);
       pg8::EpiPlain E{wsp<bf16>(kp, WS_Y), DM}; GEMM_PHASE(pg8::EpiPlain); }
-    { KP kp = kargs(); frame_refresh(F); convert_ffn<GU_F8 ? 5 : 1>(F, kp, A_W_GATE2, A_W_UP2, A_W_DOWN2); __syncthreads(); }
-#endif
-#if DUP & 1024
-    GRID_BAR();
-    { KP kp = kargs(); pg8::Gemm g{wsp<bf16>(kp, WS_MG), wsp<bf16>(kp, WS_WOUT), MR, DM, DM, DM, DM}; pg8::StaticOrder S; S.init(MR, DM, F.G, (int)blockIdx.x);
-      pg8::EpiPlain E{wsp<bf16>(kp, WS_Y), DM}; GEMM_PHASE(pg8::EpiPlain); }
-    { KP kp = kargs(); frame_refresh(F); convert_ffn<GU_F8 ? 5 : 1>(F, kp, A_W_GATE2, A_W_UP2, A_W_DOWN2); __syncthreads(); }
-#endif
-    GRID_BAR();
-#if PH & 2048
-    { KP kp = kargs(); frame_refresh(F); phase_post23<false>(F, kp); }
-#endif
-    GRID_BAR();
-#if PH & 4096
-#if FFN2_F8 && GU_F8
-    { KP kp = kargs(); frame_refresh(F); phase_u8(F, kp); }
+    { KP kp = kargs(); frame_refresh(F); convert_ffn<5>(F, kp, A_W_GATE2, A_W_UP2, A_W_DOWN2, A_G_FF2_PRE); __syncthreads(); }
+    GRID_BAR();
+    { KP kp = kargs(); frame_refresh(F); phase_post<2>(F, kp); }
     GRID_BAR();
     { KP kp = kargs(); pg8::Gemm g{wsp<bf16>(kp, WS_U), wsp<bf16>(kp, WS_WGU), MR, GU8_ROW0, DM, PU, DM}; pg8::StaticOrder S; S.init(MR, GU8_ROW0, F.G, (int)blockIdx.x, WGM_BIG, TR_BIG);
-      pg8::EpiSwiGLU8 E{wsp<unsigned char>(kp, WS_BIG), (size_t)MT * 4096}; GEMM_PHASE_SW(pg8::EpiSwiGLU8); }
+      pg8::EpiSwiGLU8 E{wsp<unsigned char>(kp, WS_BIG), (size_t)MT * 4096, wsp<float>(kp, WS_RS2)}; GEMM_PHASE_SW(pg8::EpiSwiGLU8); }
     { KP kp = kargs(); pg8::Gemm g{wsp<bf16>(kp, WS_U8), wsp<bf16>(kp, WS_WGU8), MR, GU8_TILES * 256, DM / 2, 2048, 2048}; pg8::StaticOrder S; S.init(MR, GU8_TILES * 256, F.G, (int)blockIdx.x, WGM_BIG, TR_BIG);
-      pg8::EpiSwiGLU8 E{wsp<unsigned char>(kp, WS_BIG), (size_t)MT * 4096, 86 - GU8_TILES, 1.0f / (pg8::F8_USCALE * pg8::F8_WINSCALE)};
+      pg8::EpiSwiGLU8 E{wsp<unsigned char>(kp, WS_BIG), (size_t)MT * 4096, wsp<float>(kp, WS_RS2), 86 - GU8_TILES, 1.0f / (pg8::F8_USCALE * pg8::F8_WINSCALE)};
       frame_refresh(F); pg8::gemm_phase<pg8::EpiSwiGLU8, pg8::StaticOrder, true, pg8::MidNone, true>(F.lds + RING_OFF, F.tid, g, S, E); }
     { KP kp = kargs(); frame_refresh(F); convert_down_queue8(F, kp, A_W_DOWN2, CW_CQ2); __syncthreads(); }
-#elif FFN2_F8
-    { KP kp = kargs(); pg8::Gemm g{wsp<bf16>(kp, WS_U), wsp<bf16>(kp, WS_WGU), MR, NGU, DM, PU, DM}; pg8::StaticOrder S; S.init(MR, NGU, F.G, (int)blockIdx.x, WGM_BIG, TR_BIG);
-      pg8::EpiSwiGLU8 E{wsp<unsigned char>(kp, WS_BIG), (size_t)MT * 4096}; GEMM_PHASE_SW(pg8::EpiSwiGLU8); }
-    { KP kp = kargs(); frame_refresh(F); convert_down_queue8(F, kp, A_W_DOWN2, CW_CQ2); __syncthreads(); }
-#else
-    { KP kp = kargs(); pg8::Gemm g{wsp<bf16>(kp, WS_U), wsp<bf16>(kp, WS_WGU), MR, NGU, DM, PU, DM}; pg8::StaticOrder S; S.init(MR, NGU, F.G, (int)blockIdx.x, WGM_BIG, TR_BIG);
-      pg8::EpiSwiGLU E{wsp<bf16>(kp, WS_BIG), HID_PSTR}; GEMM_PHASE_SW(pg8::EpiSwiGLU); }
-    { KP kp = kargs(); frame_refresh(F); convert_down_queue(F, kp, A_W_DOWN2, CW_CQ2); __syncthreads(); }
-#endif
-#endif
-#if DUP & 4096
-    GRID_BAR();
-    { KP kp = kargs(); pg8::Gemm g{wsp<bf16>(kp, WS_U), wsp<bf16>(kp, WS_WGU), MR, NGU, DM, PU, DM}; pg8::StaticOrder S; S.init(MR, NGU, F.G, (int)blockIdx.x, WGM_BIG, TR_BIG);
-      pg8::EpiSwiGLU E{wsp<bf16>(kp, WS_BIG), HID_PSTR}; GEMM_PHASE_SW(pg8::EpiSwiGLU); }
-#endif
-    GRID_BAR();
-#if PH & 8192
-#if FFN2_F8
+    GRID_BAR();
     { KP kp = kargs(); pg8::Gemm g{wsp<bf16>(kp, WS_BIG), wsp<bf16>(kp, WS_WD), MR, DM, DFF / 2, 2048, 2048, 5, 5, (size_t)MT * 4096, WD_PSTR}; pg8::StaticOrder S; S.init(MR, DM, F.G, (int)blockIdx.x, WGM_DOWN);
       pg8::EpiPlain E{wsp<bf16>(kp, WS_Y), DM, 1.0f / (pg8::F8_HSCALE * pg8::F8_WSCALE)};
       frame_refresh(F); pg8::gemm_phase<pg8::EpiPlain, pg8::StaticOrder, true, pg8::MidNone, true>(F.lds + RING_OFF, F.tid, g, S, E); }
-#else
-    { KP kp = kargs(); pg8::Gemm g{wsp<bf16>(kp, WS_BIG), wsp<bf16>(kp, WS_WD), MR, DM, DFF, 4096, 4096, 6, 6, HID_PSTR * 2, WD_PSTR * 2}; pg8::StaticOrder S; S.init(MR, DM, F.G, (int)blockIdx.x, WGM_DOWN);
-      pg8::EpiPlain E{wsp<bf16>(kp, WS_Y), DM}; GEMM_PHASE(pg8::EpiPlain); }
-#endif
-#endif
-    GRID_BAR();
-#if PH & 16384
-    { KP kp = kargs(); frame_refresh(F); phase_post23<true>(F, kp); }
-#endif
+    GRID_BAR();
+    { KP kp = kargs(); frame_refresh(F); phase_post<3>(F, kp); }
 #undef GRID_BAR
 #undef GEMM_PHASE
 #undef GEMM_PHASE_SW
```

New measurement: 10.12 ms. About the same (-0.0%).
